# Kernel optimization log

Hardware: AMD Instinct MI355X
Metric: run time of the kernel (lower is better)

## Reference

```python
"""One inference step of a hybrid diffusion / flow-matching backbone (2 trunk layers).

The same parameters serve two request groups:
  (i)  context pass : x_prompt (BATCH, SEQ, D_MODEL) context tokens, modulated by c_ctx,
       reading only context tokens; produces y_prompt and the per-layer context tensors.
  (ii) denoising step: x_sample (DEC_BATCH, DEC_SEQ, D_MODEL) latent grid tokens
       (row = t // GRID_W, col = t % GRID_W), modulated by c (DEC_BATCH, D_MODEL), reading all
       latent tokens (bidirectionally) plus the cached context tensors of PAST_LEN tokens.

Layer pattern: layer 0 = [half SwiGLU] -> [GQA (qk-RMSNorm, 2-D axial rotary) || bidirectional
mLSTM] -> [half SwiGLU]; layer 1 = [half SwiGLU] -> [2-D neighbourhood attention (rel-pos bias)
|| sliding-window GQA with sink] -> [half SwiGLU]; final RMSNorm.

Returned tuple:
  y_prompt        (BATCH, SEQ, D_MODEL)
  y_sample        (DEC_BATCH, DEC_SEQ, D_MODEL)
  l0 attn keys    (BATCH, SEQ, KV_A, DH)
  l0 attn values  (BATCH, SEQ, KV_A, DH)
  l0 mLSTM C      (BATCH, 2, H_B, DH, DH)   [direction: 0 forward, 1 backward]
  l0 mLSTM n      (BATCH, 2, H_B, DH)
  l0 mLSTM m      (BATCH, 2, H_B)
  l1 NA keys      (BATCH, SEQ, H_C, DH)
  l1 NA values    (BATCH, SEQ, H_C, DH)
  l1 SWA keys     (BATCH, SEQ, KV_D, DH)
  l1 SWA values   (BATCH, SEQ, KV_D, DH)
The cache_/state_ inputs have the same layouts with leading dim DEC_BATCH and PAST_LEN tokens.
"""
import functools
import jax, jax.numpy as jnp
from jax import lax
import numpy as np

D_MODEL = 1024
BATCH = 32
SEQ = 256
DEPTH = 2
DEC_BATCH = 2
DEC_SEQ = 1024
PAST_LEN = 256

GRID_W = 64
DH = 64
H_A = 8
KV_A = 2
H_B = 8
H_C = 8
H_D = 8
KV_D = 2
D_MIX_EVEN = (H_A + H_B) * DH
D_MIX_ODD = (H_C + H_D) * DH
D_FF = 2816
ADA_CHUNKS = 9
QBLOCK = 128
MLSTM_CHUNK = 64
NA_KH = 8
NA_KW = 16
NA_SLAB = 2 * NA_KW
SWA_WIN = 128
ROPE_THETA = 10000.0
ROPE_FREQS = DH // 4
ATTN_SCALE = DH ** -0.5
NEG_INF = -1e30
EPS = 1e-6
EVEN_SIZES = (H_A * DH, KV_A * DH, KV_A * DH, H_B * DH, H_B * DH, H_B * DH, 4 * H_B, H_B * DH)
ODD_SIZES = (H_C * DH, H_C * DH, H_C * DH, H_D * DH, KV_D * DH, KV_D * DH)


def rms_norm(x, g):
    xf = x.astype(jnp.float32)
    y = xf * lax.rsqrt(jnp.mean(xf * xf, axis=-1, keepdims=True) + EPS)
    return (y * g.astype(jnp.float32)).astype(x.dtype)


def modulate(h, shift, scale):
    return h * (1 + scale) + shift


def adaln(cond, w, b):
    m = jax.nn.silu(cond) @ w + b
    m = m.reshape(-1, 1, ADA_CHUNKS, D_MODEL)
    return [m[:, :, i] for i in range(ADA_CHUNKS)]


def swiglu(h, w_in, w_out):
    g, u = jnp.split(h @ w_in, 2, axis=-1)
    return (jax.nn.silu(g) * u) @ w_out


def split_cols(p, sizes):
    return jnp.split(p, np.cumsum(sizes)[:-1].tolist(), axis=-1)


def axial_rope(L, dtype):
    t = jnp.arange(L)
    pos = jnp.stack([t // GRID_W, t % GRID_W], axis=-1).astype(jnp.float32)
    freqs = ROPE_THETA ** (-jnp.arange(ROPE_FREQS, dtype=jnp.float32) / ROPE_FREQS)
    ang = (pos[:, :, None] * freqs).reshape(L, 2 * ROPE_FREQS)
    return jnp.cos(ang)[:, None, :].astype(dtype), jnp.sin(ang)[:, None, :].astype(dtype)


def apply_rope(x, cos, sin):
    x1, x2 = jnp.split(x, 2, axis=-1)
    return jnp.concatenate([x1 * cos - x2 * sin, x2 * cos + x1 * sin], axis=-1)


def attend_dense(q, k, v, sink=None):
    """GQA over all given keys, swept in QBLOCK-query blocks. q (B,L,H,DH), k/v (B,S,KV,DH)."""
    B, L, H, dh = q.shape
    KV = k.shape[2]
    G = H // KV
    nb = L // QBLOCK
    qb = q.reshape(B, nb, QBLOCK, KV, G, dh).swapaxes(0, 1)

    def block(qblk):
        s = jnp.einsum('bqkgd,bskd->bkgqs', qblk, k).astype(jnp.float32) * ATTN_SCALE
        if sink is None:
            p = jax.nn.softmax(s, axis=-1)
        else:
            sk = jnp.broadcast_to(sink.astype(jnp.float32).reshape(KV, G, 1, 1), s.shape[:-1] + (1,))
            p = jax.nn.softmax(jnp.concatenate([sk, s], axis=-1), axis=-1)[..., 1:]
        return jnp.einsum('bkgqs,bskd->bqkgd', p.astype(v.dtype), v)

    o = lax.map(block, qb)
    return o.swapaxes(0, 1).reshape(B, L, H * dh)


def swa_latent(q, k, v, k_ctx, v_ctx, sink):
    """Latent queries: |t-s| <= SWA_WIN latent keys (banded blocks) + all context keys + sink."""
    B, L, H, dh = q.shape
    KV = k.shape[2]
    G = H // KV
    nb = L // QBLOCK
    span = QBLOCK + 2 * SWA_WIN
    pad = ((0, 0), (SWA_WIN, SWA_WIN), (0, 0), (0, 0))
    kidx = jnp.arange(nb)[:, None] * QBLOCK + jnp.arange(span)[None, :]
    kb = jnp.pad(k, pad)[:, kidx]
    vb = jnp.pad(v, pad)[:, kidx]
    qb = q.reshape(B, nb, QBLOCK, KV, G, dh)
    s_loc = jnp.einsum('bnqkgd,bnskd->bnkgqs', qb, kb).astype(jnp.float32) * ATTN_SCALE
    qpos = jnp.arange(L).reshape(nb, QBLOCK)
    kpos = kidx - SWA_WIN
    ok = ((kpos[:, None, :] >= 0) & (kpos[:, None, :] < L)
          & (jnp.abs(kpos[:, None, :] - qpos[:, :, None]) <= SWA_WIN))
    s_loc = jnp.where(ok[None, :, None, None], s_loc, NEG_INF)
    s_ctx = jnp.einsum('bnqkgd,bskd->bnkgqs', qb, k_ctx).astype(jnp.float32) * ATTN_SCALE
    sk = jnp.broadcast_to(sink.astype(jnp.float32).reshape(1, 1, KV, G, 1, 1), s_ctx.shape[:-1] + (1,))
    p = jax.nn.softmax(jnp.concatenate([sk, s_ctx, s_loc], axis=-1), axis=-1).astype(v.dtype)
    P = k_ctx.shape[1]
    o = (jnp.einsum('bnkgqs,bskd->bnqkgd', p[..., 1:1 + P], v_ctx)
         + jnp.einsum('bnkgqs,bnskd->bnqkgd', p[..., 1 + P:], vb))
    return o.reshape(B, L, H * dh)


def na_latent(q, k, v, k_ctx, v_ctx, rpb):
    """2-D neighbourhood attention (min(8,ROWS) x 16 clamped window) + all context keys.
    Queries grouped in blocks of one grid row x NA_KW columns; each block gathers a
    kh-row x NA_SLAB-column slab of keys/values, masked to each query's own window."""
    B, L, H, dh = q.shape
    rows = L // GRID_W
    kh = min(NA_KH, rows)
    ncb = GRID_W // NA_KW
    r = jnp.arange(rows)
    row_idx = jnp.clip(r - kh // 2, 0, rows - kh)[:, None] + jnp.arange(kh)[None, :]
    qcol = jnp.arange(GRID_W).reshape(ncb, NA_KW)
    col_idx = (jnp.clip(jnp.arange(ncb) * NA_KW - NA_KW // 2, 0, GRID_W - NA_SLAB)[:, None]
               + jnp.arange(NA_SLAB)[None, :])
    win_start = jnp.clip(qcol - NA_KW // 2, 0, GRID_W - NA_KW)
    col_ok = ((col_idx[:, None, :] >= win_start[..., None])
              & (col_idx[:, None, :] < win_start[..., None] + NA_KW))
    mask = jnp.broadcast_to(col_ok[:, :, None, :], (ncb, NA_KW, kh, NA_SLAB)).reshape(ncb, NA_KW, kh * NA_SLAB)
    gi = row_idx[:, None, :, None]
    gj = col_idx[None, :, None, :]
    kg = k.reshape(B, rows, GRID_W, H, dh)[:, gi, gj].reshape(B, rows, ncb, kh * NA_SLAB, H, dh)
    vg = v.reshape(B, rows, GRID_W, H, dh)[:, gi, gj].reshape(B, rows, ncb, kh * NA_SLAB, H, dh)
    qg = q.reshape(B, rows, ncb, NA_KW, H, dh)
    s_win = jnp.einsum('brnqhd,brnshd->brnhqs', qg, kg).astype(jnp.float32) * ATTN_SCALE
    dy = row_idx - r[:, None] + (NA_KH - 1)
    dx = jnp.clip(col_idx[:, None, :] - qcol[..., None] + (NA_KW - 1), 0, 2 * NA_KW - 2)
    bias = rpb.astype(jnp.float32)[:, dy[:, None, None, :, None], dx[None, :, :, None, :]]
    bias = bias.transpose(1, 2, 0, 3, 4, 5).reshape(rows, ncb, H, NA_KW, kh * NA_SLAB)
    s_win = jnp.where(mask[None, None, :, None], s_win + bias[None], NEG_INF)
    s_ctx = jnp.einsum('brnqhd,bshd->brnhqs', qg, k_ctx).astype(jnp.float32) * ATTN_SCALE
    p = jax.nn.softmax(jnp.concatenate([s_ctx, s_win], axis=-1), axis=-1).astype(v.dtype)
    P = k_ctx.shape[1]
    o = (jnp.einsum('brnhqs,bshd->brnqhd', p[..., :P], v_ctx)
         + jnp.einsum('brnhqs,brnshd->brnqhd', p[..., P:], vg))
    return o.reshape(B, L, H * dh)


def mlstm_scan(q, k, v, i_pre, f_pre, C0, n0, m0):
    """Chunkwise mLSTM, one direction. q,k,v (B,L,H,DH); gates (B,L,H); state C (B,H,DH,DH),
    n (B,H,DH), m (B,H) with true memory = exp(m) * C."""
    B, L, H, dh = q.shape
    nc = L // MLSTM_CHUNK
    f32 = jnp.float32

    def chunks(a):
        return a.astype(f32).reshape((B, nc, MLSTM_CHUNK) + a.shape[2:]).swapaxes(0, 1)

    xs = (chunks(q), chunks(k) * (dh ** -0.5), chunks(v), chunks(i_pre),
          chunks(jax.nn.log_sigmoid(f_pre.astype(f32))))
    tri = jnp.tril(jnp.ones((MLSTM_CHUNK, MLSTM_CHUNK), dtype=bool))

    def step(carry, xc):
        C, n, m = carry
        qc, kc, vc, li, lf = xc
        li = li.swapaxes(1, 2)
        b = jnp.cumsum(lf.swapaxes(1, 2), axis=-1)
        d = jnp.where(tri, b[..., :, None] - b[..., None, :] + li[..., None, :], -jnp.inf)
        inter = b + m[..., None]
        mt = jnp.maximum(inter, d.max(axis=-1))
        w = jnp.exp(d - mt[..., None]) * jnp.einsum('bthd,bshd->bhts', qc, kc)
        w_inter = jnp.exp(inter - mt)
        num = (jnp.einsum('bhts,bshd->bhtd', w, vc)
               + w_inter[..., None] * jnp.einsum('bthk,bhkv->bhtv', qc, C))
        den = w.sum(axis=-1) + w_inter * jnp.einsum('bthk,bhk->bht', qc, n)
        h = num / jnp.maximum(jnp.abs(den), jnp.exp(-mt))[..., None]
        b_last = b[..., -1]
        dec = b_last[..., None] - b + li
        m_new = jnp.maximum(b_last + m, dec.max(axis=-1))
        ws = jnp.exp(dec - m_new[..., None])
        wc = jnp.exp(b_last + m - m_new)
        C_new = wc[..., None, None] * C + jnp.einsum('bhs,bshk,bshv->bhkv', ws, kc, vc)
        n_new = wc[..., None] * n + jnp.einsum('bhs,bshk->bhk', ws, kc)
        return (C_new, n_new, m_new), h.swapaxes(1, 2)

    (C, n, m), hs = lax.scan(step, (C0.astype(f32), n0.astype(f32), m0.astype(f32)), xs)
    return hs.swapaxes(0, 1).reshape(B, L, H, dh), C, n, m


def mlstm_bidir(qb, kb, vb, gates, ob, head_g, C0, n0, m0):
    """Forward + backward mLSTM scans (separate gates), summed, head-RMSNorm, output gate."""
    B, L = qb.shape[:2]
    flip = lambda a: a[:, ::-1]
    hf, Cf, nf, mf = mlstm_scan(qb, kb, vb, gates[:, :, 0], gates[:, :, 1], C0[:, 0], n0[:, 0], m0[:, 0])
    hb, Cb, nb_, mb = mlstm_scan(flip(qb), flip(kb), flip(vb), flip(gates[:, :, 2]), flip(gates[:, :, 3]),
                                 C0[:, 1], n0[:, 1], m0[:, 1])
    h = (hf + flip(hb)).astype(qb.dtype)
    y = jax.nn.sigmoid(ob) * rms_norm(h, head_g.reshape(H_B, DH)).reshape(B, L, H_B * DH)
    return y, jnp.stack([Cf, Cb], axis=1), jnp.stack([nf, nb_], axis=1), jnp.stack([mf, mb], axis=1)


def even_project(h, w_in, qk_g, gate_b):
    B, L, _ = h.shape
    qa, ka, va, qb, kb, vb, gates, ob = split_cols(h @ w_in, EVEN_SIZES)
    qa = rms_norm(qa.reshape(B, L, H_A, DH), qk_g[0])
    ka = rms_norm(ka.reshape(B, L, KV_A, DH), qk_g[1])
    va = va.reshape(B, L, KV_A, DH)
    heads = lambda a: a.reshape(B, L, H_B, DH)
    gates = (gates + gate_b).reshape(B, L, 4, H_B)
    return qa, ka, va, heads(qb), heads(kb), heads(vb), gates, ob


def even_mixer_context(h, params):
    w_in, w_out, qk_g, gate_b, head_g = params
    B = h.shape[0]
    qa, ka, va, qb, kb, vb, gates, ob = even_project(h, w_in, qk_g, gate_b)
    ya = attend_dense(qa, ka, va)
    C0 = jnp.zeros((B, 2, H_B, DH, DH), jnp.float32)
    n0 = jnp.zeros((B, 2, H_B, DH), jnp.float32)
    m0 = jnp.zeros((B, 2, H_B), jnp.float32)
    yb, C, n, m = mlstm_bidir(qb, kb, vb, gates, ob, head_g, C0, n0, m0)
    return jnp.concatenate([ya, yb], axis=-1) @ w_out, (ka, va, C, n, m)


def even_mixer_latent(h, params, cache):
    w_in, w_out, qk_g, gate_b, head_g = params
    k_ctx, v_ctx, C0, n0, m0 = cache
    L = h.shape[1]
    qa, ka, va, qb, kb, vb, gates, ob = even_project(h, w_in, qk_g, gate_b)
    cos, sin = axial_rope(L, qa.dtype)
    qa, ka = apply_rope(qa, cos, sin), apply_rope(ka, cos, sin)
    ya = attend_dense(qa, jnp.concatenate([k_ctx.astype(ka.dtype), ka], axis=1),
                      jnp.concatenate([v_ctx.astype(va.dtype), va], axis=1))
    yb = mlstm_bidir(qb, kb, vb, gates, ob, head_g, C0, n0, m0)[0]
    return jnp.concatenate([ya, yb], axis=-1) @ w_out, ()


def odd_project(h, w_in):
    B, L, _ = h.shape
    qc, kc, vc, qd, kd, vd = split_cols(h @ w_in, ODD_SIZES)
    c_heads = lambda a: a.reshape(B, L, H_C, DH)
    return (c_heads(qc), c_heads(kc), c_heads(vc), qd.reshape(B, L, H_D, DH),
            kd.reshape(B, L, KV_D, DH), vd.reshape(B, L, KV_D, DH))


def odd_mixer_context(h, params):
    w_in, w_out, rpb, sink = params
    qc, kc, vc, qd, kd, vd = odd_project(h, w_in)
    yc = attend_dense(qc, kc, vc)
    yd = attend_dense(qd, kd, vd, sink)
    return jnp.concatenate([yc, yd], axis=-1) @ w_out, (kc, vc, kd, vd)


def odd_mixer_latent(h, params, cache):
    w_in, w_out, rpb, sink = params
    kc_ctx, vc_ctx, kd_ctx, vd_ctx = cache
    L = h.shape[1]
    qc, kc, vc, qd, kd, vd = odd_project(h, w_in)
    yc = na_latent(qc, kc, vc, kc_ctx.astype(kc.dtype), vc_ctx.astype(vc.dtype), rpb)
    cos, sin = axial_rope(L, qd.dtype)
    yd = swa_latent(apply_rope(qd, cos, sin), apply_rope(kd, cos, sin), vd,
                    kd_ctx.astype(kd.dtype), vd_ctx.astype(vd.dtype), sink)
    return jnp.concatenate([yc, yd], axis=-1) @ w_out, ()


def trunk_layer(x, mod, norm_g, f1_in, f1_out, f2_in, f2_out, mixer):
    sh1, sc1, g1, sh2, sc2, g2, sh3, sc3, g3 = mod
    x = x + 0.5 * g1 * swiglu(modulate(rms_norm(x, norm_g[0]), sh1, sc1), f1_in, f1_out)
    mo, st = mixer(modulate(rms_norm(x, norm_g[1]), sh2, sc2))
    x = x + g2 * mo
    x = x + 0.5 * g3 * swiglu(modulate(rms_norm(x, norm_g[2]), sh3, sc3), f2_in, f2_out)
    return x, st


def setup_inputs(seed: int = 0) -> dict:
    key = jax.random.key(seed)
    ks = iter(list(jax.random.split(key, 80)))

    def rnd(shape, scale, offset=0.0):
        return offset + scale * jax.random.normal(next(ks), shape, jnp.float32)

    D = D_MODEL
    inp = {}
    inp['x_prompt'] = rnd((BATCH, SEQ, D), 1.0)
    inp['x_sample'] = rnd((DEC_BATCH, DEC_SEQ, D), 1.0)
    inp['cache_l0_attn_k'] = rnd((DEC_BATCH, PAST_LEN, KV_A, DH), 1.0)
    inp['cache_l0_attn_v'] = rnd((DEC_BATCH, PAST_LEN, KV_A, DH), 1.0)
    inp['state_l0_mlstm_C'] = rnd((DEC_BATCH, 2, H_B, DH, DH), 0.3)
    inp['state_l0_mlstm_n'] = rnd((DEC_BATCH, 2, H_B, DH), 0.3)
    inp['state_l0_mlstm_m'] = rnd((DEC_BATCH, 2, H_B), 1.0)
    inp['cache_l1_na_k'] = rnd((DEC_BATCH, PAST_LEN, H_C, DH), 1.0)
    inp['cache_l1_na_v'] = rnd((DEC_BATCH, PAST_LEN, H_C, DH), 1.0)
    inp['cache_l1_swa_k'] = rnd((DEC_BATCH, PAST_LEN, KV_D, DH), 1.0)
    inp['cache_l1_swa_v'] = rnd((DEC_BATCH, PAST_LEN, KV_D, DH), 1.0)
    inp['c'] = rnd((DEC_BATCH, D), 1.0)
    inp['c_ctx'] = rnd((D,), 1.0)
    inp['norm_final'] = rnd((D,), 0.05, 1.0)
    for l, (p_in, d_mix) in enumerate(((sum(EVEN_SIZES), D_MIX_EVEN), (sum(ODD_SIZES), D_MIX_ODD))):
        inp[f'ada_w_l{l}'] = rnd((D, ADA_CHUNKS * D), 0.5 * D ** -0.5)
        inp[f'ada_b_l{l}'] = rnd((ADA_CHUNKS * D,), 0.1)
        inp[f'norm_l{l}'] = rnd((3, D), 0.05, 1.0)
        inp[f'ffn1_in_l{l}'] = rnd((D, 2 * D_FF), D ** -0.5)
        inp[f'ffn1_out_l{l}'] = rnd((D_FF, D), D_FF ** -0.5)
        inp[f'ffn2_in_l{l}'] = rnd((D, 2 * D_FF), D ** -0.5)
        inp[f'ffn2_out_l{l}'] = rnd((D_FF, D), D_FF ** -0.5)
        inp[f'mix_in_l{l}'] = rnd((D, p_in), D ** -0.5)
        inp[f'mix_out_l{l}'] = rnd((d_mix, D), d_mix ** -0.5)
        if l == 0:
            inp['qk_norm_l0'] = rnd((2, DH), 0.05, 1.0)
            inp['gate_bias_l0'] = jnp.concatenate([rnd((H_B,), 0.1, -1.0), rnd((H_B,), 0.1, 3.0),
                                                   rnd((H_B,), 0.1, -1.0), rnd((H_B,), 0.1, 3.0)])
            inp['head_norm_l0'] = rnd((H_B * DH,), 0.05, 1.0)
        else:
            inp['rpb_l1'] = rnd((H_C, 2 * NA_KH - 1, 2 * NA_KW - 1), 0.1)
            inp['sink_l1'] = rnd((H_D,), 0.5)
    return inp


def reference(x_prompt, x_sample, cache_l0_attn_k, cache_l0_attn_v, state_l0_mlstm_C, state_l0_mlstm_n,
              state_l0_mlstm_m, cache_l1_na_k, cache_l1_na_v, cache_l1_swa_k, cache_l1_swa_v, c, c_ctx,
              norm_final,
              ada_w_l0, ada_b_l0, norm_l0, ffn1_in_l0, ffn1_out_l0, ffn2_in_l0, ffn2_out_l0,
              mix_in_l0, mix_out_l0, qk_norm_l0, gate_bias_l0, head_norm_l0,
              ada_w_l1, ada_b_l1, norm_l1, ffn1_in_l1, ffn1_out_l1, ffn2_in_l1, ffn2_out_l1,
              mix_in_l1, mix_out_l1, rpb_l1, sink_l1):
    common = ((ada_w_l0, ada_b_l0, norm_l0, ffn1_in_l0, ffn1_out_l0, ffn2_in_l0, ffn2_out_l0),
              (ada_w_l1, ada_b_l1, norm_l1, ffn1_in_l1, ffn1_out_l1, ffn2_in_l1, ffn2_out_l1))
    mixers = ((mix_in_l0, mix_out_l0, qk_norm_l0, gate_bias_l0, head_norm_l0),
              (mix_in_l1, mix_out_l1, rpb_l1, sink_l1))
    caches = ((cache_l0_attn_k, cache_l0_attn_v, state_l0_mlstm_C, state_l0_mlstm_n, state_l0_mlstm_m),
              (cache_l1_na_k, cache_l1_na_v, cache_l1_swa_k, cache_l1_swa_v))
    xp, xs = x_prompt, x_sample
    ctx_states = []
    for l in range(DEPTH):
        ada_w, ada_b, norm_g, f1_in, f1_out, f2_in, f2_out = common[l]
        even = l % 2 == 0
        ctx_mixer = functools.partial(even_mixer_context if even else odd_mixer_context, params=mixers[l])
        lat_mixer = functools.partial(even_mixer_latent if even else odd_mixer_latent,
                                      params=mixers[l], cache=caches[l])
        xp, st = trunk_layer(xp, adaln(c_ctx, ada_w, ada_b), norm_g, f1_in, f1_out, f2_in, f2_out, ctx_mixer)
        xs, _ = trunk_layer(xs, adaln(c, ada_w, ada_b), norm_g, f1_in, f1_out, f2_in, f2_out, lat_mixer)
        ctx_states.append(st)
    y_prompt = rms_norm(xp, norm_final)
    y_sample = rms_norm(xs, norm_final)
    (k0, v0, C0, n0, m0), (kc1, vc1, kd1, vd1) = ctx_states
    return (y_prompt, y_sample, k0, v0, C0, n0, m0, kc1, vc1, kd1, vd1)
```

## Files before the change

kernel.hip:

```cpp
#include <hip/hip_runtime.h>
#include <hip/hip_cooperative_groups.h>
#include <cstdio>
namespace cg = cooperative_groups;

#ifndef REP_MASK
#define REP_MASK 0
#endif
#ifndef SINGLE_LAUNCH
#define SINGLE_LAUNCH 1
#endif

typedef unsigned short u16;
typedef __attribute__((ext_vector_type(8))) short bf16x8;
typedef __attribute__((ext_vector_type(4))) float f32x4;
typedef __attribute__((ext_vector_type(4))) unsigned u32x4;
#define LAS __attribute__((address_space(3)))

constexpr int D = 1024, NCTX = 8192, MTOK = 10240;
constexpr int DFF = 2816, NFF = 5632;
constexpr int P0N = 2848, P0P = 3072, P1N = 2304;
constexpr int PSTR = 2944;
constexpr float EPS = 1e-6f;

enum { I_XP = 0, I_XS, I_C0K, I_C0V, I_SC, I_SN, I_SM, I_NAK, I_NAV, I_SWK, I_SWV, I_C, I_CCTX, I_NF,
       I_L0 = 14, I_L1 = 26 };
enum { L_ADAW = 0, L_ADAB, L_NORM, L_F1I, L_F1O, L_F2I, L_F2O, L_MI, L_MO, L_X0, L_X1, L_X2 };

constexpr size_t O_X = 0, O_K0 = 10485760, O_V0 = 11534336, O_C = 12582912, O_N = 14680064, O_M = 14712832,
                 O_KC1 = 14713344, O_VC1 = 18907648, O_KD1 = 23101952, O_VD1 = 24150528;

constexpr size_t SZ_WIN = (size_t)NFF * D * 2;
constexpr size_t SZ_WOUT = (size_t)D * DFF * 2;
constexpr size_t OFF_WIN = 0;
constexpr size_t OFF_WOUT = OFF_WIN + 4 * SZ_WIN;
constexpr size_t OFF_WMI0 = OFF_WOUT + 4 * SZ_WOUT;
constexpr size_t OFF_WMI1 = OFF_WMI0 + (size_t)P0P * D * 2;
constexpr size_t OFF_WMO = OFF_WMI1 + (size_t)P1N * D * 2;
constexpr size_t OFF_MOD = OFF_WMO + 2 * (size_t)D * D * 2;
constexpr size_t OFF_ROPE = OFF_MOD + 2 * 3 * 9216 * 4;
constexpr size_t OFF_CTR = OFF_ROPE + 2 * 1024 * 32 * 4;
constexpr size_t OFF_BAR = OFF_CTR + 256;
constexpr size_t OFF_XN = OFF_BAR + 16384 - 256;
constexpr size_t OFF_YMIX = OFF_XN + (size_t)MTOK * D * 2;
constexpr size_t OFF_HP = OFF_YMIX + (size_t)MTOK * D * 2;
constexpr size_t OFF_GATES = OFF_HP + (size_t)MTOK * PSTR * 2;
constexpr size_t OFF_STC = OFF_GATES + (size_t)MTOK * 32 * 4;
constexpr size_t OFF_STN = OFF_STC + (size_t)2560 * 4096 * 4;
constexpr size_t OFF_STM = OFF_STN + (size_t)2560 * 64 * 4;
constexpr size_t WS_TOTAL = OFF_STM + 2560 * 4;

constexpr int TS = 68;
constexpr int TILE_F = 64 * TS;
constexpr int SMEM_BYTES = 8 * TILE_F * 4 + 4096;
constexpr int NTH = 512;
constexpr int DYN_LDS = SMEM_BYTES + 32;

struct Params {
  const float* in[37];
  float* out;
  char* ws;
};
typedef const __attribute__((address_space(4))) Params* CP;

__device__ __forceinline__ int get_tid() { int t = threadIdx.x; asm volatile("" : "+v"(t)); return t; }
__device__ __forceinline__ u16 f2bf(float f) {
  unsigned u = __float_as_uint(f);
  u += 0x7fffu + ((u >> 16) & 1u);
  return (u16)(u >> 16);
}
__device__ __forceinline__ unsigned pack2(float a, float b) { return (unsigned)f2bf(a) | ((unsigned)f2bf(b) << 16); }
__device__ __forceinline__ float bflo(unsigned x) { return __uint_as_float(x << 16); }
__device__ __forceinline__ float bfhi(unsigned x) { return __uint_as_float(x & 0xffff0000u); }
__device__ __forceinline__ float grp16_sum(float v) {
  v += __shfl_xor(v, 1); v += __shfl_xor(v, 2); v += __shfl_xor(v, 4); v += __shfl_xor(v, 8); return v;
}
__device__ __forceinline__ float grp16_max(float v) {
  v = fmaxf(v, __shfl_xor(v, 1)); v = fmaxf(v, __shfl_xor(v, 2)); v = fmaxf(v, __shfl_xor(v, 4)); v = fmaxf(v, __shfl_xor(v, 8)); return v;
}
__device__ __forceinline__ float wave_sum(float v) {
  for (int o = 32; o; o >>= 1) v += __shfl_xor(v, o);
  return v;
}
__device__ __forceinline__ float wave_max(float v) {
  for (int o = 32; o; o >>= 1) v = fmaxf(v, __shfl_xor(v, o));
  return v;
}
__device__ __forceinline__ float wave_scan_add(float v, int lane) {
  for (int o = 1; o < 64; o <<= 1) { float t = __shfl_up(v, o); if (lane >= o) v += t; }
  return v;
}
__device__ __forceinline__ float wave_scan_max(float v, int lane) {
  for (int o = 1; o < 64; o <<= 1) { float t = __shfl_up(v, o); if (lane >= o) v = fmaxf(v, t); }
  return v;
}
__device__ __forceinline__ int cond_of(int row) { return row < NCTX ? 0 : 1 + ((row - NCTX) >> 10); }
__device__ __forceinline__ float sigmoidf_(float x) { return 1.f / (1.f + expf(-x)); }
__device__ __forceinline__ float logsigmoidf_(float x) { return fminf(x, 0.f) - log1pf(expf(-fabsf(x))); }

__device__ void conv_tile(const float* __restrict__ W, int K, int N, u16* __restrict__ Wt, int perm, int kt, int nt, float* T, int t, bool valid) {
  {
    int r = t >> 4, c4 = t & 15;
    int c = c4 * 4;
    int src;
    if (perm == 1) src = ((nt & 3) < 2 ? 0 : DFF) + (nt >> 2) * 128 + (nt & 1) * 64 + c;
    else if (perm == 2) {
      int bj = (nt & 3) >> 1, wc = (nt & 1) * 2 + (c >> 5), w = c & 31;
      src = (nt >> 2) * 256 + wc * 64 + bj * 32 + w;
    } else src = nt * 64 + c;
    bool ok = valid && (src < N);
#pragma unroll
    for (int ps = 0; ps < 4; ++ps) {
      int k = r + ps * 16;
      float4 v = make_float4(0.f, 0.f, 0.f, 0.f);
      if (ok) v = *(const float4*)(W + (size_t)(kt * 64 + k) * N + src);
      float* tt = T + k * 65 + c;
      tt[0] = v.x; tt[1] = v.y; tt[2] = v.z; tt[3] = v.w;
    }
  }
  __syncthreads();
  if (valid) {
    int n = t >> 2, kp = t & 3;
    unsigned o[8];
#pragma unroll
    for (int i = 0; i < 8; ++i) {
      float a = T[(kp * 16 + 2 * i) * 65 + n], b = T[(kp * 16 + 2 * i + 1) * 65 + n];
      o[i] = pack2(a, b);
    }
    uint4* dst = (uint4*)(Wt + (size_t)(nt * 64 + n) * K + kt * 64 + kp * 16);
    dst[0] = make_uint4(o[0], o[1], o[2], o[3]);
    dst[1] = make_uint4(o[4], o[5], o[6], o[7]);
  }
  __syncthreads();
}

__device__ void adaln_unit(CP p, int u, float* sm, int t, bool valid) {
  int l = u / 144, cg_ = u % 144;
  if (!valid) { l = 0; cg_ = 0; }
  const float* W = p->in[(l ? I_L1 : I_L0) + L_ADAW];
  const float* B = p->in[(l ? I_L1 : I_L0) + L_ADAB];
  float* sc = sm;
  float* red = sm + 3072;
  for (int i = t; i < 3072; i += 256) {
    int cnd = i >> 10, k = i & 1023;
    float v = (cnd == 0) ? p->in[I_CCTX][k] : p->in[I_C][(cnd - 1) * 1024 + k];
    sc[i] = v / (1.f + expf(-v));
  }
  __syncthreads();
  int kp = t >> 4, c4 = t & 15;
  float acc[3][4];
#pragma unroll
  for (int a = 0; a < 3; ++a)
#pragma unroll
    for (int e = 0; e < 4; ++e) acc[a][e] = 0.f;
  for (int kk = 0; kk < 64; ++kk) {
    int k = kp * 64 + kk;
    float4 w = *(const float4*)(W + (size_t)k * 9216 + cg_ * 64 + c4 * 4);
#pragma unroll
    for (int a = 0; a < 3; ++a) {
      float s = sc[a * 1024 + k];
      acc[a][0] += s * w.x; acc[a][1] += s * w.y; acc[a][2] += s * w.z; acc[a][3] += s * w.w;
    }
  }
#pragma unroll
  for (int a = 0; a < 3; ++a)
#pragma unroll
    for (int e = 0; e < 4; ++e) red[(kp * 3 + a) * 64 + c4 * 4 + e] = acc[a][e];
  __syncthreads();
  if (valid && t < 192) {
    int a = t >> 6, col = t & 63;
    float s = 0.f;
    for (int q = 0; q < 16; ++q) s += red[(q * 3 + a) * 64 + col];
    s += B[cg_ * 64 + col];
    float* mod = (float*)(p->ws + OFF_MOD);
    mod[(l * 3 + a) * 9216 + cg_ * 64 + col] = s;
  }
  __syncthreads();
}

__device__ __forceinline__ void prep_phase(CP p, float* sm) {
  const int tid = get_tid(), half = tid >> 8, t = tid & 255;
  float* smh = sm + half * 8192;
  constexpr int U_CONV = 10304, U_ADA = 288, U_ROPE = 64, U_COPY = 320;
  for (int ub = blockIdx.x * 2; ub < U_CONV; ub += gridDim.x * 2) {
    int u = ub + half;
    bool valid = u < U_CONV;
    if (!valid) u = 0;
    const float* W; u16* Wt; int K, N, perm, tt, ntn;
    if (u < 5632) {
      int mi = u / 1408; tt = u % 1408;
      int l = mi >> 1, f = mi & 1;
      W = p->in[(l ? I_L1 : I_L0) + (f ? L_F2I : L_F1I)];
      Wt = (u16*)(p->ws + OFF_WIN + mi * SZ_WIN);
      K = 1024; N = NFF; perm = 1; ntn = 88;
    } else if (u < 8448) {
      int v = u - 5632; int mi = v / 704; tt = v % 704;
      int l = mi >> 1, f = mi & 1;
      W = p->in[(l ? I_L1 : I_L0) + (f ? L_F2O : L_F1O)];
      Wt = (u16*)(p->ws + OFF_WOUT + mi * SZ_WOUT);
      K = DFF; N = 1024; perm = 0; ntn = 16;
    } else if (u < 9216) {
      tt = u - 8448; W = p->in[I_L0 + L_MI]; Wt = (u16*)(p->ws + OFF_WMI0); K = 1024; N = P0N; perm = 2; ntn = 48;
    } else if (u < 9792) {
      tt = u - 9216; W = p->in[I_L1 + L_MI]; Wt = (u16*)(p->ws + OFF_WMI1); K = 1024; N = P1N; perm = 2; ntn = 36;
    } else {
      int v = u - 9792; int l = v / 256; tt = v % 256;
      W = p->in[(l ? I_L1 : I_L0) + L_MO]; Wt = (u16*)(p->ws + OFF_WMO + (size_t)l * D * D * 2); K = 1024; N = 1024; perm = 0; ntn = 16;
    }
    int nt = tt % ntn, kt = tt / ntn;
    conv_tile(W, K, N, Wt, perm, kt, nt, smh, t, valid);
  }
  for (int ub = blockIdx.x * 2; ub < U_ADA; ub += gridDim.x * 2) {
    int u = ub + half;
    adaln_unit(p, u, smh, t, u < U_ADA);
  }
  for (int u = blockIdx.x; u < U_ROPE; u += gridDim.x) {
    int e = u * 512 + tid;
    int tk = e >> 5, i = e & 31;
    float pos = (i < 16) ? (float)(tk >> 6) : (float)(tk & 63);
    float fr = powf(10000.f, -(float)(i & 15) / 16.f);
    float ang = pos * fr;
    float* rc = (float*)(p->ws + OFF_ROPE);
    rc[e] = cosf(ang);
    rc[32768 + e] = sinf(ang);
  }
  for (int v = blockIdx.x; v < U_COPY; v += gridDim.x) {
    float4* dst = (float4*)(p->out + O_X);
#pragma unroll 4
    for (int i = 0; i < 16; ++i) {
      size_t idx = (size_t)v * 8192 + i * 512 + tid;
      float4 val = (idx < (size_t)NCTX * 256) ? ((const float4*)p->in[I_XP])[idx] : ((const float4*)p->in[I_XS])[idx - (size_t)NCTX * 256];
      dst[idx] = val;
    }
  }
}

__device__ __forceinline__ void norm_phase(CP p, int l, int which) {
  const int tid = get_tid(), lane = tid & 63, w = tid >> 6;
  float* x = p->out + O_X;
  const float* mod = (const float*)(p->ws + OFF_MOD);
  u16* xn = (u16*)(p->ws + OFF_XN);
  for (int row = blockIdx.x * 8 + w; row < MTOK; row += gridDim.x * 8) {
    float4* xr = (float4*)(x + (size_t)row * D);
    float4 v[4];
    float ss = 0.f;
#pragma unroll
    for (int i = 0; i < 4; ++i) {
      v[i] = xr[lane + i * 64];
      ss += v[i].x * v[i].x + v[i].y * v[i].y + v[i].z * v[i].z + v[i].w * v[i].w;
    }
    ss = wave_sum(ss);
    float rstd = rsqrtf(ss * (1.f / 1024.f) + EPS);
    if (which == 3) {
      const float4* g = (const float4*)p->in[I_NF];
#pragma unroll
      for (int i = 0; i < 4; ++i) {
        float4 gg = g[lane + i * 64];
        float4 o = make_float4(v[i].x * rstd * gg.x, v[i].y * rstd * gg.y, v[i].z * rstd * gg.z, v[i].w * rstd * gg.w);
        xr[lane + i * 64] = o;
      }
    } else {
      const float4* g = (const float4*)(p->in[(l ? I_L1 : I_L0) + L_NORM] + which * 1024);
      const float* mb = mod + (l * 3 + cond_of(row)) * 9216;
      const float4* sh = (const float4*)(mb + (3 * which) * 1024);
      const float4* sc = (const float4*)(mb + (3 * which + 1) * 1024);
#pragma unroll
      for (int i = 0; i < 4; ++i) {
        int q = lane + i * 64;
        float4 gg = g[q], s1 = sh[q], s2 = sc[q];
        float a = (v[i].x * rstd * gg.x) * (1.f + s2.x) + s1.x;
        float b = (v[i].y * rstd * gg.y) * (1.f + s2.y) + s1.y;
        float c = (v[i].z * rstd * gg.z) * (1.f + s2.z) + s1.z;
        float d = (v[i].w * rstd * gg.w) * (1.f + s2.w) + s1.w;
        uint2 o = make_uint2(pack2(a, b), pack2(c, d));
        *(uint2*)(xn + (size_t)row * D + q * 4) = o;
      }
    }
  }
}

enum { EPI_SWIGLU = 0, EPI_RESID = 1, EPI_MIX0 = 2, EPI_MIX1 = 3 };
constexpr int BM = 256, BK = 64, HALF = 128, HT = HALF * BK, NXCD = 8, WGM = 8;

__device__ __forceinline__ int lds_byte(int r, int c) {
  int st = (r >> 4) * 2 + (c >> 5), rr = r & 15, cc = c & 31, ob = rr * 64 + cc * 2;
  return st * 1024 + (ob ^ (((ob >> 9) & 1) << 5));
}
__device__ __forceinline__ void stage_rc(int b, int& R, int& C) {
  int st = b / 1024, sb = b % 1024, swz = sb ^ (((sb >> 9) & 1) << 5);
  R = (st >> 1) * 16 + swz / 64; C = (st & 1) * 32 + (swz % 64) / 2;
}

template <int EPI>
__device__ __forceinline__ void gemm256_tile(CP p, const u16* A, const u16* Bt, const int K,
                                             const int brow, const int bcol, int l, int gchunk, float coef, u16* shm, const int tid) {
#define SAI(b, h) ((b) * 2 + (h))
#define SBI(b, h) (4 + (b) * 2 + (h))
#define STAGE(PI, BASE, br, kt) do { \
    const char* _gb = (const char*)(BASE) + ((long)(br) * K + (long)(kt) * BK) * 2; \
    char* _lp = (char*)shm + (PI) * (HT * 2) + wave_lds; \
    __builtin_amdgcn_global_load_lds((const unsigned*)(_gb + voff0), (LAS unsigned*)(_lp), 16, 0, 0); \
    __builtin_amdgcn_global_load_lds((const unsigned*)(_gb + (long)K * 128 + voff0), (LAS unsigned*)(_lp + 8192), 16, 0, 0); } while (0)
#define LDA(dst, PI) do { unsigned _o = sw_ + a_uni; asm volatile("" : "+v"(_o)); _o &= 0x23F0u; \
    _Pragma("unroll") for (int m = 0; m < 4; ++m) _Pragma("unroll") for (int k = 0; k < 2; ++k) \
      dst[m][k] = *reinterpret_cast<const bf16x8*>((const char*)shm + (PI) * (HT * 2) + m * 2048 + k * 1024 + _o); } while (0)
#define LDB(dst, PI) do { unsigned _o = sw_ + b_uni; asm volatile("" : "+v"(_o)); _o &= 0x33F0u; \
    _Pragma("unroll") for (int n = 0; n < 2; ++n) _Pragma("unroll") for (int k = 0; k < 2; ++k) \
      dst[n][k] = *reinterpret_cast<const bf16x8*>((const char*)shm + (PI) * (HT * 2) + n * 2048 + k * 1024 + _o); } while (0)
#define MMA(ai, bj, At_, Bt_) do { __builtin_amdgcn_s_setprio(1); \
    _Pragma("unroll") for (int m = 0; m < 4; ++m) _Pragma("unroll") for (int n = 0; n < 2; ++n) _Pragma("unroll") for (int k = 0; k < 2; ++k) \
      acc[ai][bj][m][n] = __builtin_amdgcn_mfma_f32_16x16x32_bf16(At_[m][k], Bt_[n][k], acc[ai][bj][m][n], 0, 0, 0); \
    __builtin_amdgcn_s_setprio(0); } while (0)
#define WAIT_V(n) asm volatile("s_waitcnt vmcnt(" #n ")" ::: "memory")
#define WAIT_L(n) asm volatile("s_waitcnt lgkmcnt(" #n ")" ::: "memory")
#define BAR __builtin_amdgcn_s_barrier()
#define SCHED __builtin_amdgcn_sched_barrier(0)
  const int wid = __builtin_amdgcn_readfirstlane(tid >> 6), lane = tid & 63, wr = wid >> 2, wc = wid & 3, fr = lane & 15, fq = lane >> 4;
  const int wave_lds = (wid & 7) * 1024;
  unsigned voff0;
  { int r_, c_; stage_rc(tid * 16, r_, c_); voff0 = (unsigned)(r_ * K + c_) * 2u; }
  const unsigned sw_ = (unsigned)((fr * 64 + fq * 16) ^ ((((fr * 64 + fq * 16) >> 9) & 1) << 5));
  const unsigned a_uni = (unsigned)(wr * 8192), b_uni = (unsigned)(wc * 4096);
  f32x4 acc[2][2][4][2];
#pragma unroll
  for (int a = 0; a < 2; ++a)
#pragma unroll
    for (int b = 0; b < 2; ++b)
#pragma unroll
      for (int m = 0; m < 4; ++m)
#pragma unroll
        for (int n = 0; n < 2; ++n) acc[a][b][m][n] = (f32x4){0.f, 0.f, 0.f, 0.f};
  bf16x8 At[4][2], B0[2][2], B1[2][2];
  const int nt = K / BK;
  WAIT_V(0);
  __syncthreads();
  STAGE(SBI(0, 0), Bt, bcol, 0); STAGE(SAI(0, 0), A, brow, 0);
  STAGE(SBI(0, 1), Bt, bcol + HALF, 0); STAGE(SAI(0, 1), A, brow + HALF, 0);
  if (wr == 1) BAR;
  WAIT_V(4); BAR;
  STAGE(SBI(1, 0), Bt, bcol, 1); STAGE(SAI(1, 0), A, brow, 1); STAGE(SBI(1, 1), Bt, bcol + HALF, 1);
  WAIT_V(6); BAR;
  for (int t = 0; t < nt - 2; t += 2) {
    LDB(B0, SBI(0, 0)); SCHED; LDA(At, SAI(0, 0)); STAGE(SAI(1, 1), A, brow + HALF, t + 1);
    WAIT_L(8); BAR; WAIT_L(0); MMA(0, 0, At, B0); BAR; SCHED;
    LDB(B1, SBI(0, 1)); STAGE(SBI(0, 0), Bt, bcol, t + 2);
    BAR; WAIT_L(0); MMA(0, 1, At, B1); BAR;
    LDA(At, SAI(0, 1)); STAGE(SAI(0, 0), A, brow, t + 2);
    BAR; WAIT_L(0); MMA(1, 0, At, B0); BAR; SCHED;
    STAGE(SBI(0, 1), Bt, bcol + HALF, t + 2);
    WAIT_V(6); BAR; MMA(1, 1, At, B1); BAR;
    LDB(B0, SBI(1, 0)); SCHED; LDA(At, SAI(1, 0)); STAGE(SAI(0, 1), A, brow + HALF, t + 2);
    WAIT_L(8); BAR; WAIT_L(0); MMA(0, 0, At, B0); BAR; SCHED;
    LDB(B1, SBI(1, 1)); STAGE(SBI(1, 0), Bt, bcol, t + 3);
    BAR; WAIT_L(0); MMA(0, 1, At, B1); BAR;
    LDA(At, SAI(1, 1)); STAGE(SAI(1, 0), A, brow, t + 3);
    BAR; WAIT_L(0); MMA(1, 0, At, B0); BAR; SCHED;
    STAGE(SBI(1, 1), Bt, bcol + HALF, t + 3);
    WAIT_V(6); BAR; MMA(1, 1, At, B1); BAR;
  }
  { LDB(B0, SBI(0, 0)); LDA(At, SAI(0, 0)); STAGE(SAI(1, 1), A, brow + HALF, nt - 1);
    BAR; WAIT_L(0); MMA(0, 0, At, B0); BAR;
    LDB(B1, SBI(0, 1)); BAR; WAIT_L(0); MMA(0, 1, At, B1); BAR;
    LDA(At, SAI(0, 1)); WAIT_V(4); BAR; WAIT_L(0); MMA(1, 0, At, B0); MMA(1, 1, At, B1); BAR; }
  { LDB(B0, SBI(1, 0)); LDA(At, SAI(1, 0)); WAIT_V(2); BAR; WAIT_L(0); MMA(0, 0, At, B0); BAR;
    LDB(B1, SBI(1, 1)); WAIT_V(0); BAR; WAIT_L(0); MMA(0, 1, At, B1); BAR;
    LDA(At, SAI(1, 1)); BAR; WAIT_L(0); MMA(1, 0, At, B0); MMA(1, 1, At, B1); BAR; }
  if (wr == 0) BAR;
#undef SAI
#undef SBI
#undef STAGE
#undef LDA
#undef LDB
#undef MMA
#undef WAIT_V
#undef WAIT_L
#undef BAR
#undef SCHED
  if (EPI == EPI_SWIGLU) {
    u16* H = (u16*)(p->ws + OFF_HP);
    const int hc0 = (bcol >> 1) + wc * 32 + fr;
#pragma unroll
    for (int ai = 0; ai < 2; ++ai)
#pragma unroll
      for (int m = 0; m < 4; ++m)
#pragma unroll
        for (int j = 0; j < 4; ++j) {
          int row = brow + ai * 128 + wr * 64 + m * 16 + fq * 4 + j;
#pragma unroll
          for (int n = 0; n < 2; ++n) {
            float g = acc[ai][0][m][n][j], u = acc[ai][1][m][n][j];
            float h = g / (1.f + __expf(-g)) * u;
            H[(size_t)row * DFF + hc0 + n * 16] = f2bf(h);
          }
        }
  } else if (EPI == EPI_RESID) {
    float* x = p->out + O_X;
    const float* mod = (const float*)(p->ws + OFF_MOD);
#pragma unroll
    for (int ai = 0; ai < 2; ++ai)
#pragma unroll
      for (int m = 0; m < 4; ++m)
#pragma unroll
        for (int j = 0; j < 4; ++j) {
          int row = brow + ai * 128 + wr * 64 + m * 16 + fq * 4 + j;
          const float* gp = mod + (l * 3 + cond_of(row)) * 9216 + gchunk * 1024;
#pragma unroll
          for (int bj = 0; bj < 2; ++bj)
#pragma unroll
            for (int n = 0; n < 2; ++n) {
              int col = bcol + bj * 128 + wc * 32 + n * 16 + fr;
              size_t idx = (size_t)row * D + col;
              x[idx] = x[idx] + coef * gp[col] * acc[ai][bj][m][n][j];
            }
        }
  } else {
    u16* proj = (u16*)(p->ws + OFF_HP);
    const bool isctx = brow < NCTX;
    const int c0 = bcol + wc * 64;
    const float* rc = (const float*)(p->ws + OFF_ROPE);
    bool do_norm = false, do_rope = false;
    const float* ng = nullptr;
    float* o32 = nullptr; int ostr = 0;
    bool elementwise = false;
    if (EPI == EPI_MIX0) {
      if (c0 < 512) { do_norm = true; ng = p->in[I_L0 + L_X0]; do_rope = !isctx; }
      else if (c0 < 640) { do_norm = true; ng = p->in[I_L0 + L_X0] + 64; do_rope = !isctx; if (isctx) { o32 = p->out + O_K0 + (c0 - 512); ostr = 128; } }
      else if (c0 < 768) { if (isctx) { o32 = p->out + O_V0 + (c0 - 640); ostr = 128; } }
      else if (c0 >= 2304) elementwise = true;
    } else {
      if (c0 < 512) {}
      else if (c0 < 1024) { if (isctx) { o32 = p->out + O_KC1 + (c0 - 512); ostr = 512; } }
      else if (c0 < 1536) { if (isctx) { o32 = p->out + O_VC1 + (c0 - 1024); ostr = 512; } }
      else if (c0 < 2048) { do_rope = !isctx; }
      else if (c0 < 2176) { do_rope = !isctx; if (isctx) { o32 = p->out + O_KD1 + (c0 - 2048); ostr = 128; } }
      else { if (isctx) { o32 = p->out + O_VD1 + (c0 - 2176); ostr = 128; } }
    }
    if (elementwise) {
      float* gates = (float*)(p->ws + OFF_GATES);
      const float* gb = p->in[I_L0 + L_X1];
#pragma unroll
      for (int ai = 0; ai < 2; ++ai)
#pragma unroll
        for (int m = 0; m < 4; ++m)
#pragma unroll
          for (int j = 0; j < 4; ++j) {
            int row = brow + ai * 128 + wr * 64 + m * 16 + fq * 4 + j;
#pragma unroll
            for (int bj = 0; bj < 2; ++bj)
#pragma unroll
              for (int n = 0; n < 2; ++n) {
                int col = c0 + bj * 32 + n * 16 + fr;
                float v = acc[ai][bj][m][n][j];
                if (col < 2336) gates[(size_t)row * 32 + (col - 2304)] = v + gb[col - 2304];
                else if (col < P0N) proj[(size_t)row * PSTR + col] = f2bf(v);
              }
          }
    } else {
#pragma unroll
      for (int ai = 0; ai < 2; ++ai)
#pragma unroll
        for (int m = 0; m < 4; ++m)
#pragma unroll
          for (int j = 0; j < 4; ++j) {
            int row = brow + ai * 128 + wr * 64 + m * 16 + fq * 4 + j;
            float v0 = acc[ai][0][m][0][j], v1 = acc[ai][0][m][1][j], v2 = acc[ai][1][m][0][j], v3 = acc[ai][1][m][1][j];
            if (do_norm) {
              float ss = v0 * v0 + v1 * v1 + v2 * v2 + v3 * v3;
              ss = grp16_sum(ss);
              float rstd = rsqrtf(ss * (1.f / 64.f) + EPS);
              v0 = v0 * rstd * ng[fr]; v1 = v1 * rstd * ng[16 + fr]; v2 = v2 * rstd * ng[32 + fr]; v3 = v3 * rstd * ng[48 + fr];
            }
            if (do_rope) {
              int tk = (row - NCTX) & 1023;
              float ca = rc[tk * 32 + fr], sa = rc[32768 + tk * 32 + fr];
              float cb = rc[tk * 32 + 16 + fr], sb = rc[32768 + tk * 32 + 16 + fr];
              float a0 = v0 * ca - v2 * sa, a2 = v2 * ca + v0 * sa;
              float a1 = v1 * cb - v3 * sb, a3 = v3 * cb + v1 * sb;
              v0 = a0; v1 = a1; v2 = a2; v3 = a3;
            }
            u16* pr = proj + (size_t)row * PSTR + c0 + fr;
            pr[0] = f2bf(v0); pr[16] = f2bf(v1); pr[32] = f2bf(v2); pr[48] = f2bf(v3);
            if (o32) {
              float* o = o32 + (size_t)row * ostr + fr;
              o[0] = v0; o[16] = v1; o[32] = v2; o[48] = v3;
            }
          }
    }
  }
}

template <int EPI>
__device__ __forceinline__ void gemm_phase(CP p, const u16* A, const u16* Bt, int K, int nN, int l, int gchunk, float coef, u16* smem) {
  const int tid = get_tid();
  const int nM = MTOK / BM, nwg = nM * nN;
  for (int t = blockIdx.x; t < nwg; t += gridDim.x) {
    int wgid = t;
    { int q = nwg / NXCD, r = nwg % NXCD, xcd = wgid % NXCD, off = wgid / NXCD;
      wgid = (xcd < r ? xcd * (q + 1) : r * (q + 1) + (xcd - r) * q) + off; }
    int nig = WGM * nN, gid = wgid / nig, fm = gid * WGM, gsz = min(nM - fm, WGM);
    int pm = fm + ((wgid % nig) % gsz), pn = (wgid % nig) / gsz;
    gemm256_tile<EPI>(p, A, Bt, K, pm * BM, pn * BM, l, gchunk, coef, smem, tid);
  }
}

__device__ __forceinline__ void load_tile_bf16(float* dst, const u16* src, long rstride, float scale, int tid) {
  int r = tid >> 2, part = tid & 3;
  const uint4* s = (const uint4*)(src + (long)r * rstride + part * 16);
  uint4 a = s[0], b = s[1];
  float4* d = (float4*)(dst + r * TS + part * 16);
  d[0] = make_float4(bflo(a.x) * scale, bfhi(a.x) * scale, bflo(a.y) * scale, bfhi(a.y) * scale);
  d[1] = make_float4(bflo(a.z) * scale, bfhi(a.z) * scale, bflo(a.w) * scale, bfhi(a.w) * scale);
  d[2] = make_float4(bflo(b.x) * scale, bfhi(b.x) * scale, bflo(b.y) * scale, bfhi(b.y) * scale);
  d[3] = make_float4(bflo(b.z) * scale, bfhi(b.z) * scale, bflo(b.w) * scale, bfhi(b.w) * scale);
}
__device__ __forceinline__ void load_tile_f32(float* dst, const float* src, long rstride, int tid) {
  int r = tid >> 2, part = tid & 3;
  const float4* s = (const float4*)(src + (long)r * rstride + part * 16);
  float4* d = (float4*)(dst + r * TS + part * 16);
  d[0] = s[0]; d[1] = s[1]; d[2] = s[2]; d[3] = s[3];
}
__device__ __forceinline__ void qk_micro(const float* Qs, const float* Ks, int ty, int tx, float s[4][4]) {
#pragma unroll
  for (int i = 0; i < 4; ++i)
#pragma unroll
    for (int j = 0; j < 4; ++j) s[i][j] = 0.f;
#pragma unroll 2
  for (int d4 = 0; d4 < 16; ++d4) {
    float4 q[4], k[4];
#pragma unroll
    for (int i = 0; i < 4; ++i) q[i] = *(const float4*)(Qs + (ty * 4 + i) * TS + d4 * 4);
#pragma unroll
    for (int j = 0; j < 4; ++j) k[j] = *(const float4*)(Ks + (tx + 16 * j) * TS + d4 * 4);
#pragma unroll
    for (int i = 0; i < 4; ++i)
#pragma unroll
      for (int j = 0; j < 4; ++j)
        s[i][j] += q[i].x * k[j].x + q[i].y * k[j].y + q[i].z * k[j].z + q[i].w * k[j].w;
  }
}
__device__ __forceinline__ void pv_micro(const float* Ps, const float* Vs, int ty, int tx, float o[4][4]) {
#pragma unroll 2
  for (int s4 = 0; s4 < 16; ++s4) {
    float4 pp[4], v[4];
#pragma unroll
    for (int i = 0; i < 4; ++i) pp[i] = *(const float4*)(Ps + (ty * 4 + i) * TS + s4 * 4);
#pragma unroll
    for (int q = 0; q < 4; ++q) v[q] = *(const float4*)(Vs + (s4 * 4 + q) * TS + tx * 4);
#pragma unroll
    for (int i = 0; i < 4; ++i) {
      o[i][0] += pp[i].x * v[0].x + pp[i].y * v[1].x + pp[i].z * v[2].x + pp[i].w * v[3].x;
      o[i][1] += pp[i].x * v[0].y + pp[i].y * v[1].y + pp[i].z * v[2].y + pp[i].w * v[3].y;
      o[i][2] += pp[i].x * v[0].z + pp[i].y * v[1].z + pp[i].z * v[2].z + pp[i].w * v[3].z;
      o[i][3] += pp[i].x * v[0].w + pp[i].y * v[1].w + pp[i].z * v[2].w + pp[i].w * v[3].w;
    }
  }
}

struct AttnDesc {
  int qrow0, qcol, ocol;
  const float* ck; const float* cv; int cstride; int nctx;
  int krow0, nloc, kcol, vcol;
  int mode;
  int a0;
  int r0;
  const float* rpb;
  float sink; int has_sink;
};

constexpr int AS_ = 72;
__device__ __forceinline__ void attn_item(CP p, const AttnDesc& d, float* sm) {
  const int tid = get_tid(), w = tid >> 6, lane = tid & 63, fr = lane & 15, fq = lane >> 4, half = w >> 2;
  const u16* proj = (const u16*)(p->ws + OFF_HP);
  u16* Ks = (u16*)sm;
  u16* Vt = Ks + 64 * AS_;
  u16* Ps = Vt + 64 * AS_ + w * (16 * AS_);
  bf16x8 qf[2];
  {
    const u16* qp = proj + (size_t)(d.qrow0 + w * 16 + fr) * PSTR + d.qcol + fq * 8;
    qf[0] = *(const bf16x8*)(qp);
    qf[1] = *(const bf16x8*)(qp + 32);
  }
  float m_i[4], l_i[4];
  f32x4 o[4];
#pragma unroll
  for (int j = 0; j < 4; ++j) {
    m_i[j] = d.has_sink ? d.sink : -1e30f;
    l_i[j] = (d.has_sink && fr == 0) ? 1.f : 0.f;
  }
#pragma unroll
  for (int n = 0; n < 4; ++n) o[n] = (f32x4){0.f, 0.f, 0.f, 0.f};
  const int ntiles = d.nctx + d.nloc;
  const int lrow = tid >> 3, lc8 = tid & 7;
  float4 kf0, kf1, vf0, vf1;
  u32x4 kq, vq;
  auto issue = [&](int tile) {
    if (tile < d.nctx) {
      const size_t off = (size_t)(tile * 64 + lrow) * d.cstride + lc8 * 8;
      kf0 = *(const float4*)(d.ck + off); kf1 = *(const float4*)(d.ck + off + 4);
      vf0 = *(const float4*)(d.cv + off); vf1 = *(const float4*)(d.cv + off + 4);
    } else {
      const u16* base = proj + (size_t)(d.krow0 + (tile - d.nctx) * 64 + lrow) * PSTR + lc8 * 8;
      kq = *(const u32x4*)(base + d.kcol);
      vq = *(const u32x4*)(base + d.vcol);
    }
  };
  issue(0);
  for (int tile = 0; tile < ntiles; ++tile) {
    __syncthreads();
    if (tile < d.nctx) {
      kq = (u32x4){pack2(kf0.x, kf0.y), pack2(kf0.z, kf0.w), pack2(kf1.x, kf1.y), pack2(kf1.z, kf1.w)};
      vq = (u32x4){pack2(vf0.x, vf0.y), pack2(vf0.z, vf0.w), pack2(vf1.x, vf1.y), pack2(vf1.z, vf1.w)};
    }
    *(u32x4*)(Ks + lrow * AS_ + lc8 * 8) = kq;
    {
      u16* vt = Vt + (lc8 * 8) * AS_ + lrow;
      vt[0 * AS_] = (u16)(vq.x & 0xffff); vt[1 * AS_] = (u16)(vq.x >> 16);
      vt[2 * AS_] = (u16)(vq.y & 0xffff); vt[3 * AS_] = (u16)(vq.y >> 16);
      vt[4 * AS_] = (u16)(vq.z & 0xffff); vt[5 * AS_] = (u16)(vq.z >> 16);
      vt[6 * AS_] = (u16)(vq.w & 0xffff); vt[7 * AS_] = (u16)(vq.w >> 16);
    }
    __syncthreads();
    if (tile + 1 < ntiles) issue(tile + 1);
    const int lt = tile - d.nctx;
    f32x4 sacc[4];
#pragma unroll
    for (int n = 0; n < 4; ++n) sacc[n] = (f32x4){0.f, 0.f, 0.f, 0.f};
#pragma unroll
    for (int ks = 0; ks < 2; ++ks)
#pragma unroll
      for (int n = 0; n < 4; ++n) {
        bf16x8 kb = *(const bf16x8*)(Ks + (n * 16 + fr) * AS_ + ks * 32 + fq * 8);
        sacc[n] = __builtin_amdgcn_mfma_f32_16x16x32_bf16(qf[ks], kb, sacc[n], 0, 0, 0);
      }
    float sv[4][4];
#pragma unroll
    for (int n = 0; n < 4; ++n)
#pragma unroll
      for (int j = 0; j < 4; ++j) sv[j][n] = sacc[n][j] * 0.125f;
    if (lt >= 0 && d.mode == 1) {
      const int rq = d.a0 + half;
      const int kr = d.r0 + lt;
      const int rq0 = min(max(rq - 4, 0), 8);
      const bool rowok = (kr >= rq0) && (kr < rq0 + 8);
      const int dy = min(max(kr - rq + 7, 0), 14);
      const float* rp = d.rpb + dy * 31;
#pragma unroll
      for (int j = 0; j < 4; ++j) {
        int qc = (w & 3) * 16 + fq * 4 + j;
        int ws = min(max(qc - 8, 0), 48);
#pragma unroll
        for (int n = 0; n < 4; ++n) {
          int kc = n * 16 + fr;
          bool ok = rowok && (kc >= ws) && (kc < ws + 16);
          int dx = min(max(kc - qc + 15, 0), 30);
          sv[j][n] = ok ? sv[j][n] + rp[dx] : -1e30f;
        }
      }
    } else if (lt >= 0 && d.mode == 2) {
      const int off = d.a0 + lt * 64 - half * 64;
#pragma unroll
      for (int j = 0; j < 4; ++j)
#pragma unroll
        for (int n = 0; n < 4; ++n) {
          int dd = off + (n * 16 + fr) - ((w & 3) * 16 + fq * 4 + j);
          bool ok = (dd <= 128) && (dd >= -128);
          sv[j][n] = ok ? sv[j][n] : -1e30f;
        }
    }
#pragma unroll
    for (int j = 0; j < 4; ++j) {
      float mx = fmaxf(fmaxf(sv[j][0], sv[j][1]), fmaxf(sv[j][2], sv[j][3]));
      mx = grp16_max(mx);
      float mn = fmaxf(m_i[j], mx);
      float alpha = __expf(m_i[j] - mn);
      float rs = 0.f;
#pragma unroll
      for (int n = 0; n < 4; ++n) {
        float pj = __expf(sv[j][n] - mn);
        rs += pj;
        Ps[(fq * 4 + j) * AS_ + n * 16 + fr] = f2bf(pj);
      }
      l_i[j] = l_i[j] * alpha + rs;
      m_i[j] = mn;
#pragma unroll
      for (int n = 0; n < 4; ++n) o[n][j] *= alpha;
    }
    __builtin_amdgcn_wave_barrier();
#pragma unroll
    for (int ks = 0; ks < 2; ++ks) {
      bf16x8 pa = *(const bf16x8*)(Ps + fr * AS_ + ks * 32 + fq * 8);
#pragma unroll
      for (int n = 0; n < 4; ++n) {
        bf16x8 vb = *(const bf16x8*)(Vt + (n * 16 + fr) * AS_ + ks * 32 + fq * 8);
        o[n] = __builtin_amdgcn_mfma_f32_16x16x32_bf16(pa, vb, o[n], 0, 0, 0);
      }
    }
    __builtin_amdgcn_wave_barrier();
  }
  u16* ymix = (u16*)(p->ws + OFF_YMIX);
#pragma unroll
  for (int j = 0; j < 4; ++j) {
    float inv = 1.f / grp16_sum(l_i[j]);
    u16* yp = ymix + (size_t)(d.qrow0 + w * 16 + fq * 4 + j) * D + d.ocol + fr;
#pragma unroll
    for (int n = 0; n < 4; ++n) yp[n * 16] = f2bf(o[n][j] * inv);
  }
}

__device__ __forceinline__ int st_slot(int isctx, int b, int dir, int head, int cc) {
  int ch = (b * 2 + dir) * 8 + head;
  return isctx ? (ch * 4 + cc) : (2048 + ch * 16 + cc);
}

__device__ __forceinline__ void mlstm_state_item(CP p, int isctx, int b, int head, float* sm) {
  const int tid = get_tid(), dir = tid >> 8, t = tid & 255, ty = t >> 4, tx = t & 15, lane = t & 63;
  const u16* proj = (const u16*)(p->ws + OFF_HP);
  const float* gates = (const float*)(p->ws + OFF_GATES);
  float* stC = (float*)(p->ws + OFF_STC);
  float* stn = (float*)(p->ws + OFF_STN);
  float* stm = (float*)(p->ws + OFF_STM);
  float* Ks = sm + (dir * 2) * TILE_F; float* Vs = sm + (dir * 2 + 1) * TILE_F;
  float* sws = sm + 8 * TILE_F + dir * 256;
  float* sn = sws + 64;
  float* ssc = sn + 64;
  const int nc = isctx ? 4 : 16, L = isctx ? 256 : 1024;
  const int seq0 = isctx ? b * 256 : NCTX + b * 1024;
  float c[4][4];
  float m;
  __syncthreads();
  if (isctx) {
#pragma unroll
    for (int i = 0; i < 4; ++i)
#pragma unroll
      for (int j = 0; j < 4; ++j) c[i][j] = 0.f;
    if (t < 64) sn[t] = 0.f;
    m = 0.f;
  } else {
    int ch = (b * 2 + dir) * 8 + head;
    const float* C0 = p->in[I_SC] + (size_t)ch * 4096;
#pragma unroll
    for (int i = 0; i < 4; ++i) {
      float4 v = *(const float4*)(C0 + (ty * 4 + i) * 64 + tx * 4);
      c[i][0] = v.x; c[i][1] = v.y; c[i][2] = v.z; c[i][3] = v.w;
    }
    if (t < 64) sn[t] = p->in[I_SN][ch * 64 + t];
    m = p->in[I_SM][ch];
  }
  for (int cc = 0; cc < nc; ++cc) {
    __syncthreads();
    const int slot = st_slot(isctx, b, dir, head, cc);
#pragma unroll
    for (int i = 0; i < 4; ++i)
      *(float4*)(stC + (size_t)slot * 4096 + (ty * 4 + i) * 64 + tx * 4) = make_float4(c[i][0], c[i][1], c[i][2], c[i][3]);
    if (t < 64) stn[slot * 64 + t] = sn[t];
    if (t == 0) stm[slot] = m;
    const int tok0 = dir ? (L - 1 - cc * 64) : cc * 64;
    const long rs = dir ? -(long)PSTR : (long)PSTR;
    const u16* base = proj + (size_t)(seq0 + tok0) * PSTR;
    load_tile_bf16(Ks, base + 1280 + head * 64, rs, 0.125f, t);
    load_tile_bf16(Vs, base + 1792 + head * 64, rs, 1.f, t);
    if (t < 64) {
      int tr = seq0 + (dir ? tok0 - lane : tok0 + lane);
      float li = gates[(size_t)tr * 32 + (dir * 2) * 8 + head];
      float fp = gates[(size_t)tr * 32 + (dir * 2 + 1) * 8 + head];
      float lf = logsigmoidf_(fp);
      float bb = wave_scan_add(lf, lane);
      float a = li - bb;
      float amax = wave_max(a);
      float blast = __shfl(bb, 63);
      float mnew = blast + fmaxf(m, amax);
      sws[lane] = expf(blast + a - mnew);
      if (lane == 0) { ssc[0] = expf(blast + m - mnew); ssc[1] = mnew; }
    }
    __syncthreads();
    const float wc = ssc[0];
    m = ssc[1];
#pragma unroll
    for (int i = 0; i < 4; ++i)
#pragma unroll
      for (int j = 0; j < 4; ++j) c[i][j] *= wc;
    float nacc = 0.f;
#pragma unroll 4
    for (int s = 0; s < 64; ++s) {
      float w = sws[s];
      float4 kk = *(const float4*)(Ks + s * TS + ty * 4);
      float4 vv = *(const float4*)(Vs + s * TS + tx * 4);
      float k0 = kk.x * w, k1 = kk.y * w, k2 = kk.z * w, k3 = kk.w * w;
      c[0][0] += k0 * vv.x; c[0][1] += k0 * vv.y; c[0][2] += k0 * vv.z; c[0][3] += k0 * vv.w;
      c[1][0] += k1 * vv.x; c[1][1] += k1 * vv.y; c[1][2] += k1 * vv.z; c[1][3] += k1 * vv.w;
      c[2][0] += k2 * vv.x; c[2][1] += k2 * vv.y; c[2][2] += k2 * vv.z; c[2][3] += k2 * vv.w;
      c[3][0] += k3 * vv.x; c[3][1] += k3 * vv.y; c[3][2] += k3 * vv.z; c[3][3] += k3 * vv.w;
      if (t < 64) nacc += w * Ks[s * TS + t];
    }
    if (t < 64) sn[t] = wc * sn[t] + nacc;
  }
  __syncthreads();
  if (isctx) {
    int ch = (b * 2 + dir) * 8 + head;
    float* Co = p->out + O_C + (size_t)ch * 4096;
#pragma unroll
    for (int i = 0; i < 4; ++i)
      *(float4*)(Co + (ty * 4 + i) * 64 + tx * 4) = make_float4(c[i][0], c[i][1], c[i][2], c[i][3]);
    if (t < 64) p->out[O_N + ch * 64 + t] = sn[t];
    if (t == 0) p->out[O_M + ch] = m;
  }
}

__device__ __forceinline__ void mlstm_out_item(CP p, int isctx, int b, int head, int c, float* sm) {
  const int tid = get_tid(), dir = tid >> 8, t = tid & 255, ty = t >> 4, tx = t & 15, lane = t & 63;
  const u16* proj = (const u16*)(p->ws + OFF_HP);
  const float* gates = (const float*)(p->ws + OFF_GATES);
  const float* stC = (const float*)(p->ws + OFF_STC);
  const float* stn = (const float*)(p->ws + OFF_STN);
  const float* stm = (const float*)(p->ws + OFF_STM);
  float* Qs = sm + (dir * 4) * TILE_F; float* KCs = Qs + TILE_F; float* Vs = Qs + 2 * TILE_F; float* Ws = Qs + 3 * TILE_F;
  float* Ws1 = sm + 7 * TILE_F;
  float* sa = sm + 8 * TILE_F + dir * 256;
  float* sM = sa + 64;
  float* sb = sM + 64;
  float* sn = sb + 64;
  const int nc = isctx ? 4 : 16;
  const int mb = (isctx ? b * 256 : NCTX + b * 1024) + c * 64;
  const int cc = dir ? nc - 1 - c : c;
  const int slot = st_slot(isctx, b, dir, head, cc);
  const float m0 = stm[slot];
  __syncthreads();
  const long rs = dir ? -(long)PSTR : (long)PSTR;
  const u16* base = proj + (size_t)(mb + (dir ? 63 : 0)) * PSTR;
  load_tile_bf16(Qs, base + 768 + head * 64, rs, 1.f, t);
  load_tile_bf16(KCs, base + 1280 + head * 64, rs, 0.125f, t);
  load_tile_bf16(Vs, base + 1792 + head * 64, rs, 1.f, t);
  if (t < 64) {
    int tr = mb + (dir ? 63 - lane : lane);
    float li = gates[(size_t)tr * 32 + (dir * 2) * 8 + head];
    float fp = gates[(size_t)tr * 32 + (dir * 2 + 1) * 8 + head];
    float lf = logsigmoidf_(fp);
    float bb = wave_scan_add(lf, lane);
    float a = li - bb;
    float pm = wave_scan_max(a, lane);
    sa[lane] = a; sM[lane] = fmaxf(m0, pm); sb[lane] = bb;
    sn[lane] = stn[slot * 64 + lane];
  }
  __syncthreads();
  float hd[4][4];
  {
    float s[4][4];
    qk_micro(Qs, KCs, ty, tx, s);
    float rsum[4];
#pragma unroll
    for (int i = 0; i < 4; ++i) {
      int tq = ty * 4 + i;
      float Mt = sM[tq];
      float r = 0.f;
#pragma unroll
      for (int j = 0; j < 4; ++j) {
        int sidx = tx + 16 * j;
        float w = (sidx <= tq) ? expf(sa[sidx] - Mt) * s[i][j] : 0.f;
        Ws[tq * TS + sidx] = w;
        r += w;
      }
      rsum[i] = grp16_sum(r);
    }
    __syncthreads();
    load_tile_f32(KCs, stC + (size_t)slot * 4096, 64, t);
    __syncthreads();
    float num[4][4], qc[4][4];
#pragma unroll
    for (int i = 0; i < 4; ++i)
#pragma unroll
      for (int j = 0; j < 4; ++j) { num[i][j] = 0.f; qc[i][j] = 0.f; }
    pv_micro(Ws, Vs, ty, tx, num);
    pv_micro(Qs, KCs, ty, tx, qc);
#pragma unroll
    for (int i = 0; i < 4; ++i) {
      int tq = ty * 4 + i;
      float4 q4 = *(const float4*)(Qs + tq * TS + tx * 4);
      float4 n4 = *(const float4*)(sn + tx * 4);
      float qn = q4.x * n4.x + q4.y * n4.y + q4.z * n4.z + q4.w * n4.w;
      qn = grp16_sum(qn);
      float Mt = sM[tq];
      float wi = expf(m0 - Mt);
      float den = rsum[i] + wi * qn;
      float mt = sb[tq] + Mt;
      float dn = fmaxf(fabsf(den), expf(-mt));
      float inv = 1.f / dn;
#pragma unroll
      for (int j = 0; j < 4; ++j) hd[i][j] = (num[i][j] + wi * qc[i][j]) * inv;
    }
  }
  __syncthreads();
  if (dir == 1) {
#pragma unroll
    for (int i = 0; i < 4; ++i)
      *(float4*)(Ws1 + (63 - (ty * 4 + i)) * TS + tx * 4) = make_float4(hd[i][0], hd[i][1], hd[i][2], hd[i][3]);
  }
  __syncthreads();
  if (dir == 0) {
    const float* hg = p->in[I_L0 + L_X2] + head * 64 + tx * 4;
    u16* ymix = (u16*)(p->ws + OFF_YMIX);
#pragma unroll
    for (int i = 0; i < 4; ++i) {
      float4 v = *(const float4*)(Ws1 + (ty * 4 + i) * TS + tx * 4);
      float h0 = hd[i][0] + v.x, h1 = hd[i][1] + v.y, h2 = hd[i][2] + v.z, h3 = hd[i][3] + v.w;
      float ss = h0 * h0 + h1 * h1 + h2 * h2 + h3 * h3;
      ss = grp16_sum(ss);
      float rstd = rsqrtf(ss * (1.f / 64.f) + EPS);
      int tr = mb + ty * 4 + i;
      uint2 ob = *(const uint2*)(proj + (size_t)tr * PSTR + 2336 + head * 64 + tx * 4);
      float y0 = sigmoidf_(bflo(ob.x)) * (h0 * rstd * hg[0]);
      float y1 = sigmoidf_(bfhi(ob.x)) * (h1 * rstd * hg[1]);
      float y2 = sigmoidf_(bflo(ob.y)) * (h2 * rstd * hg[2]);
      float y3 = sigmoidf_(bfhi(ob.y)) * (h3 * rstd * hg[3]);
      *(uint2*)(ymix + (size_t)tr * D + 512 + head * 64 + tx * 4) = make_uint2(pack2(y0, y1), pack2(y2, y3));
    }
  }
}

__device__ __forceinline__ int next_item(int* ctr, int* s_item) {
  __syncthreads();
  if (get_tid() == 0) *s_item = atomicAdd(ctr, 1);
  __syncthreads();
  return *s_item;
}

__device__ __forceinline__ void mix0_phase_a(CP p, float* sm, int* s_item, int coff) {
  int* ctr = (int*)(p->ws + OFF_CTR) + 0 + coff;
  for (;;) {
    int it = next_item(ctr, s_item);
    if (it >= 912) break;
    if (it >= 128 && it < 144) {
      int v = it - 128; int b = v >> 3, head = v & 7;
      mlstm_state_item(p, 0, b, head, sm);
    } else if (it >= 656) {
      int v = it - 656; int b = v >> 3, head = v & 7;
      mlstm_state_item(p, 1, b, head, sm);
    } else {
      AttnDesc d;
      d.mode = 0; d.a0 = 0; d.r0 = 0; d.rpb = nullptr; d.sink = 0.f; d.has_sink = 0;
      if (it < 128) {
        int b = it >> 6, h = (it >> 3) & 7, qb = it & 7;
        d.qrow0 = NCTX + b * 1024 + qb * 128; d.qcol = h * 64; d.ocol = h * 64;
        d.ck = p->in[I_C0K] + (size_t)b * 256 * 128 + (h >> 2) * 64; d.cv = p->in[I_C0V] + (size_t)b * 256 * 128 + (h >> 2) * 64;
        d.cstride = 128; d.nctx = 4;
        d.krow0 = NCTX + b * 1024; d.nloc = 16; d.kcol = 512 + (h >> 2) * 64; d.vcol = 640 + (h >> 2) * 64;
      } else {
        int v = it - 144; int b = v >> 4, h = (v >> 1) & 7, qb = v & 1;
        d.qrow0 = b * 256 + qb * 128; d.qcol = h * 64; d.ocol = h * 64;
        d.ck = nullptr; d.cv = nullptr; d.cstride = 0; d.nctx = 0;
        d.krow0 = b * 256; d.nloc = 4; d.kcol = 512 + (h >> 2) * 64; d.vcol = 640 + (h >> 2) * 64;
      }
      attn_item(p, d, sm);
    }
  }
}

__device__ __forceinline__ void mix0_phase_b(CP p, float* sm, int* s_item, int coff) {
  int* ctr = (int*)(p->ws + OFF_CTR) + 1 + coff;
  for (;;) {
    int it = next_item(ctr, s_item);
    if (it >= 1280) break;
    if (it < 256) {
      int b = it >> 7, head = (it >> 4) & 7, c = it & 15;
      mlstm_out_item(p, 0, b, head, c, sm);
    } else {
      int v = it - 256; int b = v >> 5, head = (v >> 2) & 7, c = v & 3;
      mlstm_out_item(p, 1, b, head, c, sm);
    }
  }
}

__device__ __forceinline__ void mix1_phase(CP p, float* sm, int* s_item, int coff) {
  int* ctr = (int*)(p->ws + OFF_CTR) + 2 + coff;
  const float* sink = p->in[I_L1 + L_X1];
  for (;;) {
    int it = next_item(ctr, s_item);
    if (it >= 1280) break;
    AttnDesc d;
    d.mode = 0; d.a0 = 0; d.r0 = 0; d.rpb = nullptr; d.sink = 0.f; d.has_sink = 0;
    if (it < 128) {
      int b = it >> 6, h = (it >> 3) & 7, r = (it & 7) * 2;
      int r0 = min(max(r - 4, 0), 8);
      int r1 = min(max(r + 1 - 4, 0), 8) + 8;
      d.qrow0 = NCTX + b * 1024 + r * 64; d.qcol = h * 64; d.ocol = h * 64;
      d.ck = p->in[I_NAK] + (size_t)b * 256 * 512 + h * 64; d.cv = p->in[I_NAV] + (size_t)b * 256 * 512 + h * 64;
      d.cstride = 512; d.nctx = 4;
      d.krow0 = NCTX + b * 1024 + r0 * 64; d.nloc = r1 - r0; d.kcol = 512 + h * 64; d.vcol = 1024 + h * 64;
      d.mode = 1; d.a0 = r; d.r0 = r0; d.rpb = p->in[I_L1 + L_X0] + h * 15 * 31;
    } else if (it < 256) {
      int v = it - 128; int b = v >> 6, h = (v >> 3) & 7, qb = v & 7;
      int t0 = qb * 128;
      int s0 = max(t0 - 128, 0);
      int s1 = min(t0 + 256, 1024);
      d.qrow0 = NCTX + b * 1024 + t0; d.qcol = 1536 + h * 64; d.ocol = 512 + h * 64;
      d.ck = p->in[I_SWK] + (size_t)b * 256 * 128 + (h >> 2) * 64; d.cv = p->in[I_SWV] + (size_t)b * 256 * 128 + (h >> 2) * 64;
      d.cstride = 128; d.nctx = 4;
      d.krow0 = NCTX + b * 1024 + s0; d.nloc = (s1 - s0) >> 6; d.kcol = 2048 + (h >> 2) * 64; d.vcol = 2176 + (h >> 2) * 64;
      d.mode = 2; d.a0 = s0 - t0;
      d.sink = sink[h]; d.has_sink = 1;
    } else if (it < 768) {
      int v = it - 256; int b = v >> 4, h = (v >> 1) & 7, qb = v & 1;
      d.qrow0 = b * 256 + qb * 128; d.qcol = h * 64; d.ocol = h * 64;
      d.ck = nullptr; d.cv = nullptr; d.cstride = 0; d.nctx = 0;
      d.krow0 = b * 256; d.nloc = 4; d.kcol = 512 + h * 64; d.vcol = 1024 + h * 64;
    } else {
      int v = it - 768; int b = v >> 4, h = (v >> 1) & 7, qb = v & 1;
      d.qrow0 = b * 256 + qb * 128; d.qcol = 1536 + h * 64; d.ocol = 512 + h * 64;
      d.ck = nullptr; d.cv = nullptr; d.cstride = 0; d.nctx = 0;
      d.krow0 = b * 256; d.nloc = 4; d.kcol = 2048 + (h >> 2) * 64; d.vcol = 2176 + (h >> 2) * 64;
      d.sink = sink[h]; d.has_sink = 1;
    }
    attn_item(p, d, sm);
  }
}

#define XB_TMO      128
#define XB_XCNT(j)  (256  + 64 * (j))
#define XB_XSUB(j)  (1280 + 64 * (j))
#define XB_XGEN(j)  (2304 + 64 * (j))
#define XB_TOP      3328
#define XB_TOPGEN   3392
#define XCD_BAR_WORDS 3456
#define XB_SPIN_CAP (1u << 22)
__device__ __forceinline__ unsigned xb_ld(unsigned* p) { return __hip_atomic_load(p, __ATOMIC_RELAXED, __HIP_MEMORY_SCOPE_AGENT); }
__device__ __forceinline__ unsigned xb_add(unsigned* p, unsigned v) { return __hip_atomic_fetch_add(p, v, __ATOMIC_RELAXED, __HIP_MEMORY_SCOPE_AGENT); }
__device__ __forceinline__ unsigned xb_xcc_id() { return (unsigned)__builtin_amdgcn_s_getreg((3 << 11) | 20) & 0xFu; }
#define XB_SPIN(cond, bar) do { unsigned _sp = 0; while (cond) { __builtin_amdgcn_s_sleep(1); \
    if ((++_sp & 255u) == 0u) { if (xb_ld(&(bar)[XB_TMO])) break; if (_sp > XB_SPIN_CAP) { atomicAdd(&(bar)[XB_TMO], 1u); break; } } } } while (0)
struct XcdBarrier { unsigned* bar; unsigned x; volatile LAS unsigned* st; };
__device__ __forceinline__ XcdBarrier xcd_barrier_post(unsigned* bar, volatile LAS unsigned* st) {
  XcdBarrier b; b.bar = bar; b.x = xb_xcc_id(); b.st = st;
  if (threadIdx.x == 0) (void)xb_add(&bar[XB_XCNT(b.x)], 1u);
  return b;
}
__device__ __forceinline__ void xcd_barrier_complete(unsigned* bar, unsigned x, unsigned& nloc, unsigned& nx) {
  const unsigned G = gridDim.x * gridDim.y * gridDim.z;
  unsigned sum, cnt, mine, sp = 0u;
  for (;;) {
    sum = 0u; cnt = 0u; mine = 0u;
#pragma unroll
    for (unsigned j = 0; j < 16; ++j) { const unsigned c = xb_ld(&bar[XB_XCNT(j)]); sum += c; cnt += (c > 0u) ? 1u : 0u; mine = (j == x) ? c : mine; }
    if (sum == G) break;
    __builtin_amdgcn_s_sleep(1);
    if ((++sp & 255u) == 0u) { if (xb_ld(&bar[XB_TMO])) break; if (sp > XB_SPIN_CAP) { atomicAdd(&bar[XB_TMO], 1u); break; } }
  }
  nloc = mine > 0u ? mine : 1u; nx = cnt > 0u ? cnt : 1u;
}
__device__ __forceinline__ void xcd_barrier(const XcdBarrier& b) {
  asm volatile("s_waitcnt vmcnt(0)" ::: "memory");
  __syncthreads();
  if (threadIdx.x == 0) {
    unsigned* bar = b.bar;
    __builtin_amdgcn_s_waitcnt(0);
    unsigned nloc = b.st[0], nx = b.st[1];
    if (nloc == 0u) { xcd_barrier_complete(bar, b.x, nloc, nx); b.st[0] = nloc; b.st[1] = nx; }
    const unsigned old = xb_add(&bar[XB_XSUB(b.x)], 1u);
    const unsigned gen = old / nloc;
    if (old + 1u == (gen + 1u) * nloc) {
      __builtin_amdgcn_fence(__ATOMIC_RELEASE, "agent");
      asm volatile("s_waitcnt vmcnt(0)" ::: "memory");
      const unsigned og = xb_add(&bar[XB_TOP], 1u);
      const unsigned tg = og / nx;
      if (og + 1u == (tg + 1u) * nx) xb_add(&bar[XB_TOPGEN], 1u);
      else XB_SPIN(xb_ld(&bar[XB_TOPGEN]) == tg, bar);
      __builtin_amdgcn_fence(__ATOMIC_ACQUIRE, "agent");
      xb_add(&bar[XB_XGEN(b.x)], 1u);
      asm volatile("s_waitcnt vmcnt(0)" ::: "memory");
    } else {
      XB_SPIN(xb_ld(&bar[XB_XGEN(b.x)]) == gen, bar);
      __builtin_amdgcn_fence(__ATOMIC_ACQUIRE, "agent");
      asm volatile("s_waitcnt vmcnt(0)" ::: "memory");
    }
  }
  __syncthreads();
}

constexpr int NPHASE = 23;

__device__ __forceinline__ void run_phase(CP p, int ph, char* smem, int* s_item, const int dry) {
  float* smf = (float*)smem;
  u16* smh = (u16*)smem;
  const u16* xn = (const u16*)(p->ws + OFF_XN);
  const u16* hp = (const u16*)(p->ws + OFF_HP);
  const u16* ymix = (const u16*)(p->ws + OFF_YMIX);
  if (ph == 0) { prep_phase(p, smf); return; }
  if (ph == 22) { norm_phase(p, 0, 3); return; }
  int l = (ph - 1) / 11, q = (ph - 1) % 11;
  if (l == 1 && q >= 6) q += 1;
  if (q == 0 || q == 3 || q == 8) { norm_phase(p, l, q == 0 ? 0 : (q == 3 ? 1 : 2)); return; }
  if (q == 1 || q == 9) {
    const int f = (q == 9) ? 1 : 0;
    gemm_phase<EPI_SWIGLU>(p, xn, (const u16*)(p->ws + OFF_WIN + (l * 2 + f) * SZ_WIN), 1024, 22, l, 0, 0.f, smh);
    return;
  }
  if (q == 2 || q == 7 || q == 10) {
    const u16* A = (q == 7) ? ymix : hp;
    const u16* Bt = (q == 7) ? (const u16*)(p->ws + OFF_WMO + (size_t)l * D * D * 2)
                             : (const u16*)(p->ws + OFF_WOUT + (l * 2 + (q == 10 ? 1 : 0)) * SZ_WOUT);
    const int K = (q == 7) ? 1024 : DFF;
    const int gch = (q == 2) ? 2 : (q == 7 ? 5 : 8);
    const float coef = dry ? 0.f : ((q == 7) ? 1.f : 0.5f);
    gemm_phase<EPI_RESID>(p, A, Bt, K, 4, l, gch, coef, smh);
    return;
  }
  if (q == 4) {
    if (l == 0) gemm_phase<EPI_MIX0>(p, xn, (const u16*)(p->ws + OFF_WMI0), 1024, 12, l, 0, 0.f, smh);
    else gemm_phase<EPI_MIX1>(p, xn, (const u16*)(p->ws + OFF_WMI1), 1024, 9, l, 0, 0.f, smh);
    return;
  }
  if (q == 5) { if (l == 0) mix0_phase_a(p, smf, s_item, dry * 3); else mix1_phase(p, smf, s_item, dry * 3); return; }
  if (q == 6) { mix0_phase_b(p, smf, s_item, dry * 3); return; }
}

__global__ void __launch_bounds__(512, 2) mega(Params kp, int ph0, int ph1, int dry) {
  extern __shared__ __attribute__((aligned(16))) char smem[];
  int* s_item_p = (int*)(smem + SMEM_BYTES);
  uint4* xb_words_p = (uint4*)(smem + SMEM_BYTES + 16);
  if (threadIdx.x == 0) *xb_words_p = make_uint4(0u, 0u, 0u, 0u);
  __syncthreads();
  XcdBarrier xb = xcd_barrier_post((unsigned*)(kp.ws + OFF_BAR), (volatile LAS unsigned*)xb_words_p);
  if (ph1 < 0) cg::this_grid().sync();
  for (int ph = ph0; ph < ph1; ++ph) {
    if (ph > ph0) xcd_barrier(xb);
    CP p = (CP)__builtin_amdgcn_kernarg_segment_ptr();
    asm volatile("" : "+s"(p));
    run_phase(p, ph, smem, s_item_p, dry);
  }
}

extern "C" void kernel_launch(void* const* d_in, const int* in_sizes, int n_in, void* d_out, int out_size, void* d_ws,
                              size_t ws_size, hipStream_t stream) {
  static int grid_blocks = 0;
  if (!grid_blocks) {
    int dev = 0, cus = 0, per_cu = 0;
    hipGetDevice(&dev);
    hipDeviceGetAttribute(&cus, hipDeviceAttributeMultiprocessorCount, dev);
    hipFuncSetAttribute((const void*)mega, hipFuncAttributeMaxDynamicSharedMemorySize, DYN_LDS);
    hipOccupancyMaxActiveBlocksPerMultiprocessor(&per_cu, mega, NTH, DYN_LDS);
    if (per_cu > 1) per_cu = 1;
    if (per_cu < 1) per_cu = 1;
    grid_blocks = cus * per_cu;
  }
  if (ws_size < WS_TOTAL) fprintf(stderr, "workspace too small: %zu < %zu\n", ws_size, (size_t)WS_TOTAL);
  Params p{};
  for (int i = 0; i < 37; ++i) p.in[i] = (const float*)d_in[i];
  p.out = (float*)d_out;
  p.ws = (char*)d_ws;
  hipMemsetAsync((char*)d_ws + OFF_CTR, 0, 16384, stream);
#if SINGLE_LAUNCH
  int ph0 = 0, ph1 = NPHASE, dry = 0;
  void* args[] = {&p, &ph0, &ph1, &dry};
  hipError_t e = hipLaunchCooperativeKernel((void*)mega, dim3(grid_blocks), dim3(NTH), args, DYN_LDS, stream);
  if (e != hipSuccess) fprintf(stderr, "cooperative launch failed: %s (grid %d)\n", hipGetErrorString(e), grid_blocks);
#else
  for (int ph = 0; ph < NPHASE; ++ph) {
    mega<<<grid_blocks, NTH, DYN_LDS, stream>>>(p, ph, ph + 1, 0);
    int q = (ph - 1) % 11; const int l = (ph - 1) / 11; if (l == 1 && q >= 6) q += 1;
    const bool mid = ph > 0 && ph < 22;
    const bool is_gemm1 = mid && (q == 1 || q == 9), is_gemm2 = mid && (q == 2 || q == 10), is_gmix = mid && (q == 4 || q == 7);
    const bool is_mix = mid && (q == 5 || q == 6), is_norm = mid && (q == 0 || q == 3 || q == 8);
    if (((REP_MASK & 1) && is_gemm1) || ((REP_MASK & 2) && is_gemm2) || ((REP_MASK & 4) && is_gmix) || ((REP_MASK & 8) && is_mix) ||
        ((REP_MASK & 16) && ph == 0) || ((REP_MASK & 32) && is_norm))
      mega<<<grid_blocks, NTH, DYN_LDS, stream>>>(p, ph, ph + 1, 1);
  }
#endif
}
```

Before: 1.779 ms.

## Fold RMSNorm+adaLN into GEMM epilogues and weights, removing separate norm phases

```diff
diff --git a/kernel.hip b/kernel.hip
--- a/kernel.hip
+++ b/kernel.hip
@@ -40,7 +40,10 @@
 constexpr size_t OFF_ROPE = OFF_MOD + 2 * 3 * 9216 * 4;
 constexpr size_t OFF_CTR = OFF_ROPE + 2 * 1024 * 32 * 4;
 constexpr size_t OFF_BAR = OFF_CTR + 256;
-constexpr size_t OFF_XN = OFF_BAR + 16384 - 256;
+constexpr size_t OFF_ROWSS = OFF_CTR + 16384;
+constexpr size_t OFF_BIAS = OFF_ROWSS + (size_t)7 * MTOK * 4;
+constexpr size_t ZERO_BYTES = 16384 + (size_t)7 * MTOK * 4 + (size_t)2 * 3 * 3 * NFF * 4;
+constexpr size_t OFF_XN = OFF_CTR + ZERO_BYTES;
 constexpr size_t OFF_YMIX = OFF_XN + (size_t)MTOK * D * 2;
 constexpr size_t OFF_HP = OFF_YMIX + (size_t)MTOK * D * 2;
 constexpr size_t OFF_GATES = OFF_HP + (size_t)MTOK * PSTR * 2;
@@ -97,7 +100,8 @@
 __device__ __forceinline__ float sigmoidf_(float x) { return 1.f / (1.f + expf(-x)); }
 __device__ __forceinline__ float logsigmoidf_(float x) { return fminf(x, 0.f) - log1pf(expf(-fabsf(x))); }
 
-__device__ void conv_tile(const float* __restrict__ W, int K, int N, u16* __restrict__ Wt, int perm, int kt, int nt, float* T, int t, bool valid) {
+__device__ void conv_tile(const float* __restrict__ W, int K, int N, u16* __restrict__ Wt, int perm, int kt, int nt, float* T, int t, bool valid,
+                          const float* shp, float* biasp) {
   {
     int r = t >> 4, c4 = t & 15;
     int c = c4 * 4;
@@ -117,7 +121,21 @@
       tt[0] = v.x; tt[1] = v.y; tt[2] = v.z; tt[3] = v.w;
     }
   }
-  __syncthreads();
+  if (biasp && t < 192) T[4224 + t] = shp[(t >> 6) * 9216 + kt * 64 + (t & 63)];
+  __syncthreads();
+  if (valid && biasp && t < 192) {
+    int a = t >> 6, c = t & 63;
+    int src;
+    if (perm == 1) src = ((nt & 3) < 2 ? 0 : DFF) + (nt >> 2) * 128 + (nt & 1) * 64 + c;
+    else { int bj = (nt & 3) >> 1, wc = (nt & 1) * 2 + (c >> 5), w = c & 31; src = (nt >> 2) * 256 + wc * 64 + bj * 32 + w; }
+    if (src < N) {
+      const float* sh = T + 4224 + a * 64;
+      float acc = 0.f;
+#pragma unroll 16
+      for (int k = 0; k < 64; ++k) acc += sh[k] * T[k * 65 + c];
+      unsafeAtomicAdd(biasp + a * NFF + src, acc);
+    }
+  }
   if (valid) {
     int n = t >> 2, kp = t & 3;
     unsigned o[8];
@@ -177,41 +195,31 @@
   __syncthreads();
 }
 
-__device__ __forceinline__ void prep_phase(CP p, float* sm) {
+__device__ __forceinline__ void prep_a_phase(CP p, float* sm) {
   const int tid = get_tid(), half = tid >> 8, t = tid & 255;
   float* smh = sm + half * 8192;
-  constexpr int U_CONV = 10304, U_ADA = 288, U_ROPE = 64, U_COPY = 320;
+  constexpr int U_CONV = 3328, U_ADA = 288, U_ROPE = 64;
+  for (int ub = blockIdx.x * 2; ub < U_ADA; ub += gridDim.x * 2) {
+    int u = ub + half;
+    adaln_unit(p, u, smh, t, u < U_ADA);
+  }
   for (int ub = blockIdx.x * 2; ub < U_CONV; ub += gridDim.x * 2) {
     int u = ub + half;
     bool valid = u < U_CONV;
     if (!valid) u = 0;
-    const float* W; u16* Wt; int K, N, perm, tt, ntn;
-    if (u < 5632) {
-      int mi = u / 1408; tt = u % 1408;
-      int l = mi >> 1, f = mi & 1;
-      W = p->in[(l ? I_L1 : I_L0) + (f ? L_F2I : L_F1I)];
-      Wt = (u16*)(p->ws + OFF_WIN + mi * SZ_WIN);
-      K = 1024; N = NFF; perm = 1; ntn = 88;
-    } else if (u < 8448) {
-      int v = u - 5632; int mi = v / 704; tt = v % 704;
+    const float* W; u16* Wt; int K, tt;
+    if (u < 2816) {
+      int mi = u / 704; tt = u % 704;
       int l = mi >> 1, f = mi & 1;
       W = p->in[(l ? I_L1 : I_L0) + (f ? L_F2O : L_F1O)];
       Wt = (u16*)(p->ws + OFF_WOUT + mi * SZ_WOUT);
-      K = DFF; N = 1024; perm = 0; ntn = 16;
-    } else if (u < 9216) {
-      tt = u - 8448; W = p->in[I_L0 + L_MI]; Wt = (u16*)(p->ws + OFF_WMI0); K = 1024; N = P0N; perm = 2; ntn = 48;
-    } else if (u < 9792) {
-      tt = u - 9216; W = p->in[I_L1 + L_MI]; Wt = (u16*)(p->ws + OFF_WMI1); K = 1024; N = P1N; perm = 2; ntn = 36;
+      K = DFF;
     } else {
-      int v = u - 9792; int l = v / 256; tt = v % 256;
-      W = p->in[(l ? I_L1 : I_L0) + L_MO]; Wt = (u16*)(p->ws + OFF_WMO + (size_t)l * D * D * 2); K = 1024; N = 1024; perm = 0; ntn = 16;
-    }
-    int nt = tt % ntn, kt = tt / ntn;
-    conv_tile(W, K, N, Wt, perm, kt, nt, smh, t, valid);
-  }
-  for (int ub = blockIdx.x * 2; ub < U_ADA; ub += gridDim.x * 2) {
-    int u = ub + half;
-    adaln_unit(p, u, smh, t, u < U_ADA);
+      int v = u - 2816; int l = v / 256; tt = v % 256;
+      W = p->in[(l ? I_L1 : I_L0) + L_MO]; Wt = (u16*)(p->ws + OFF_WMO + (size_t)l * D * D * 2); K = 1024;
+    }
+    int nt = tt % 16, kt = tt / 16;
+    conv_tile(W, K, 1024, Wt, 0, kt, nt, smh, t, valid, nullptr, nullptr);
   }
   for (int u = blockIdx.x; u < U_ROPE; u += gridDim.x) {
     int e = u * 512 + tid;
@@ -223,57 +231,72 @@
     rc[e] = cosf(ang);
     rc[32768 + e] = sinf(ang);
   }
-  for (int v = blockIdx.x; v < U_COPY; v += gridDim.x) {
-    float4* dst = (float4*)(p->out + O_X);
-#pragma unroll 4
-    for (int i = 0; i < 16; ++i) {
-      size_t idx = (size_t)v * 8192 + i * 512 + tid;
-      float4 val = (idx < (size_t)NCTX * 256) ? ((const float4*)p->in[I_XP])[idx] : ((const float4*)p->in[I_XS])[idx - (size_t)NCTX * 256];
-      dst[idx] = val;
-    }
-  }
-}
-
-__device__ __forceinline__ void norm_phase(CP p, int l, int which) {
+}
+
+__device__ __forceinline__ void prep_b_phase(CP p, float* sm, const int dry) {
+  const int tid = get_tid(), half = tid >> 8, t = tid & 255, lane = tid & 63, w = tid >> 6;
+  float* smh = sm + half * 8192;
+  const float* mod = (const float*)(p->ws + OFF_MOD);
+  float* bias = (float*)(p->ws + OFF_BIAS);
+  constexpr int U_CONV = 6976;
+  for (int ub = blockIdx.x * 2; ub < U_CONV; ub += gridDim.x * 2) {
+    int u = ub + half;
+    bool valid = u < U_CONV;
+    if (!valid) u = 0;
+    const float* W; u16* Wt; int N, perm, tt, ntn, l, which;
+    if (u < 5632) {
+      int mi = u / 1408; tt = u % 1408;
+      l = mi >> 1; int f = mi & 1; which = f ? 2 : 0;
+      W = p->in[(l ? I_L1 : I_L0) + (f ? L_F2I : L_F1I)];
+      Wt = (u16*)(p->ws + OFF_WIN + mi * SZ_WIN);
+      N = NFF; perm = 1; ntn = 88;
+    } else if (u < 6400) {
+      tt = u - 5632; l = 0; which = 1; W = p->in[I_L0 + L_MI]; Wt = (u16*)(p->ws + OFF_WMI0); N = P0N; perm = 2; ntn = 48;
+    } else {
+      tt = u - 6400; l = 1; which = 1; W = p->in[I_L1 + L_MI]; Wt = (u16*)(p->ws + OFF_WMI1); N = P1N; perm = 2; ntn = 36;
+    }
+    int nt = tt % ntn, kt = tt / ntn;
+    conv_tile(W, 1024, N, Wt, perm, kt, nt, smh, t, valid, mod + (l * 3) * 9216 + (3 * which) * 1024, dry ? nullptr : bias + (size_t)((l * 3 + which) * 3) * NFF);
+  }
+  {
+    float* x = p->out + O_X;
+    u16* xn = (u16*)(p->ws + OFF_XN);
+    float* rowss = (float*)(p->ws + OFF_ROWSS);
+    const float4* g = (const float4*)(p->in[I_L0 + L_NORM]);
+    for (int row = blockIdx.x * 8 + w; row < MTOK; row += gridDim.x * 8) {
+      const float4* src = (row < NCTX) ? (const float4*)(p->in[I_XP] + (size_t)row * D) : (const float4*)(p->in[I_XS] + (size_t)(row - NCTX) * D);
+      float4* xr = (float4*)(x + (size_t)row * D);
+      const float4* sc = (const float4*)(mod + (size_t)cond_of(row) * 9216 + 1024);
+      float ss = 0.f;
+#pragma unroll
+      for (int i = 0; i < 4; ++i) {
+        int q = lane + i * 64;
+        float4 v = src[q];
+        ss += v.x * v.x + v.y * v.y + v.z * v.z + v.w * v.w;
+        xr[q] = v;
+        float4 gg = g[q], s2 = sc[q];
+        uint2 o = make_uint2(pack2(v.x * (gg.x * (1.f + s2.x)), v.y * (gg.y * (1.f + s2.y))), pack2(v.z * (gg.z * (1.f + s2.z)), v.w * (gg.w * (1.f + s2.w))));
+        *(uint2*)(xn + (size_t)row * D + q * 4) = o;
+      }
+      ss = wave_sum(ss);
+      if (lane == 0) rowss[row] = ss;
+    }
+  }
+}
+
+__device__ __forceinline__ void final_phase(CP p) {
   const int tid = get_tid(), lane = tid & 63, w = tid >> 6;
   float* x = p->out + O_X;
-  const float* mod = (const float*)(p->ws + OFF_MOD);
-  u16* xn = (u16*)(p->ws + OFF_XN);
+  const float* rowss = (const float*)(p->ws + OFF_ROWSS) + 6 * MTOK;
+  const float4* g = (const float4*)p->in[I_NF];
   for (int row = blockIdx.x * 8 + w; row < MTOK; row += gridDim.x * 8) {
     float4* xr = (float4*)(x + (size_t)row * D);
-    float4 v[4];
-    float ss = 0.f;
+    const float rstd = rsqrtf(rowss[row] * (1.f / 1024.f) + EPS);
 #pragma unroll
     for (int i = 0; i < 4; ++i) {
-      v[i] = xr[lane + i * 64];
-      ss += v[i].x * v[i].x + v[i].y * v[i].y + v[i].z * v[i].z + v[i].w * v[i].w;
-    }
-    ss = wave_sum(ss);
-    float rstd = rsqrtf(ss * (1.f / 1024.f) + EPS);
-    if (which == 3) {
-      const float4* g = (const float4*)p->in[I_NF];
-#pragma unroll
-      for (int i = 0; i < 4; ++i) {
-        float4 gg = g[lane + i * 64];
-        float4 o = make_float4(v[i].x * rstd * gg.x, v[i].y * rstd * gg.y, v[i].z * rstd * gg.z, v[i].w * rstd * gg.w);
-        xr[lane + i * 64] = o;
-      }
-    } else {
-      const float4* g = (const float4*)(p->in[(l ? I_L1 : I_L0) + L_NORM] + which * 1024);
-      const float* mb = mod + (l * 3 + cond_of(row)) * 9216;
-      const float4* sh = (const float4*)(mb + (3 * which) * 1024);
-      const float4* sc = (const float4*)(mb + (3 * which + 1) * 1024);
-#pragma unroll
-      for (int i = 0; i < 4; ++i) {
-        int q = lane + i * 64;
-        float4 gg = g[q], s1 = sh[q], s2 = sc[q];
-        float a = (v[i].x * rstd * gg.x) * (1.f + s2.x) + s1.x;
-        float b = (v[i].y * rstd * gg.y) * (1.f + s2.y) + s1.y;
-        float c = (v[i].z * rstd * gg.z) * (1.f + s2.z) + s1.z;
-        float d = (v[i].w * rstd * gg.w) * (1.f + s2.w) + s1.w;
-        uint2 o = make_uint2(pack2(a, b), pack2(c, d));
-        *(uint2*)(xn + (size_t)row * D + q * 4) = o;
-      }
+      int q = lane + i * 64;
+      float4 v = xr[q], gg = g[q];
+      xr[q] = make_float4(v.x * rstd * gg.x, v.y * rstd * gg.y, v.z * rstd * gg.z, v.w * rstd * gg.w);
     }
   }
 }
@@ -292,7 +315,7 @@
 
 template <int EPI>
 __device__ __forceinline__ void gemm256_tile(CP p, const u16* A, const u16* Bt, const int K,
-                                             const int brow, const int bcol, int l, int gchunk, float coef, u16* shm, const int tid) {
+                                             const int brow, const int bcol, int l, int gchunk, float coef, int nid, u16* shm, const int tid) {
 #define SAI(b, h) ((b) * 2 + (h))
 #define SBI(b, h) (4 + (b) * 2 + (h))
 #define STAGE(PI, BASE, br, kt) do { \
@@ -378,6 +401,11 @@
   if (EPI == EPI_SWIGLU) {
     u16* H = (u16*)(p->ws + OFF_HP);
     const int hc0 = (bcol >> 1) + wc * 32 + fr;
+    const float* rowss = (const float*)(p->ws + OFF_ROWSS) + (size_t)nid * MTOK;
+    const float* bias = (const float*)(p->ws + OFF_BIAS) + (size_t)(nid * 3 + cond_of(brow)) * NFF;
+    float bg[2], bu[2];
+#pragma unroll
+    for (int n = 0; n < 2; ++n) { bg[n] = bias[hc0 + n * 16]; bu[n] = bias[DFF + hc0 + n * 16]; }
 #pragma unroll
     for (int ai = 0; ai < 2; ++ai)
 #pragma unroll
@@ -385,9 +413,10 @@
 #pragma unroll
         for (int j = 0; j < 4; ++j) {
           int row = brow + ai * 128 + wr * 64 + m * 16 + fq * 4 + j;
+          const float rstd = rsqrtf(rowss[row] * (1.f / 1024.f) + EPS);
 #pragma unroll
           for (int n = 0; n < 2; ++n) {
-            float g = acc[ai][0][m][n][j], u = acc[ai][1][m][n][j];
+            float g = acc[ai][0][m][n][j] * rstd + bg[n], u = acc[ai][1][m][n][j] * rstd + bu[n];
             float h = g / (1.f + __expf(-g)) * u;
             H[(size_t)row * DFF + hc0 + n * 16] = f2bf(h);
           }
@@ -395,6 +424,23 @@
   } else if (EPI == EPI_RESID) {
     float* x = p->out + O_X;
     const float* mod = (const float*)(p->ws + OFF_MOD);
+    u16* xn = (u16*)(p->ws + OFF_XN);
+    float* rowss = (float*)(p->ws + OFF_ROWSS) + (size_t)nid * MTOK;
+    const int cnd = cond_of(brow);
+    const float* gp = mod + (l * 3 + cnd) * 9216 + gchunk * 1024;
+    const bool has_next = nid < 6;
+    const int ln = (nid % 6) / 3, wn = nid % 3;
+    const float* ngp = p->in[(ln ? I_L1 : I_L0) + L_NORM] + wn * 1024;
+    const float* scp = mod + (ln * 3 + cnd) * 9216 + (3 * wn + 1) * 1024;
+    float gt[2][2], gs[2][2];
+#pragma unroll
+    for (int bj = 0; bj < 2; ++bj)
+#pragma unroll
+      for (int n = 0; n < 2; ++n) {
+        int col = bcol + bj * 128 + wc * 32 + n * 16 + fr;
+        gt[bj][n] = coef * gp[col];
+        gs[bj][n] = has_next ? ngp[col] * (1.f + scp[col]) : 0.f;
+      }
 #pragma unroll
     for (int ai = 0; ai < 2; ++ai)
 #pragma unroll
@@ -402,21 +448,33 @@
 #pragma unroll
         for (int j = 0; j < 4; ++j) {
           int row = brow + ai * 128 + wr * 64 + m * 16 + fq * 4 + j;
-          const float* gp = mod + (l * 3 + cond_of(row)) * 9216 + gchunk * 1024;
+          float ss = 0.f;
 #pragma unroll
           for (int bj = 0; bj < 2; ++bj)
 #pragma unroll
             for (int n = 0; n < 2; ++n) {
               int col = bcol + bj * 128 + wc * 32 + n * 16 + fr;
               size_t idx = (size_t)row * D + col;
-              x[idx] = x[idx] + coef * gp[col] * acc[ai][bj][m][n][j];
+              float xv = x[idx] + gt[bj][n] * acc[ai][bj][m][n][j];
+              x[idx] = xv;
+              ss += xv * xv;
+              if (has_next) xn[idx] = f2bf(xv * gs[bj][n]);
             }
+          ss = grp16_sum(ss);
+          if (fr == 0 && nid < 7) unsafeAtomicAdd(rowss + row, ss);
         }
   } else {
     u16* proj = (u16*)(p->ws + OFF_HP);
     const bool isctx = brow < NCTX;
     const int c0 = bcol + wc * 64;
     const float* rc = (const float*)(p->ws + OFF_ROPE);
+    const float* rowss = (const float*)(p->ws + OFF_ROWSS) + (size_t)nid * MTOK;
+    const float* bias = (const float*)(p->ws + OFF_BIAS) + (size_t)(nid * 3 + cond_of(brow)) * NFF;
+    float bz[2][2];
+#pragma unroll
+    for (int bj = 0; bj < 2; ++bj)
+#pragma unroll
+      for (int n = 0; n < 2; ++n) { int col = c0 + bj * 32 + n * 16 + fr; bz[bj][n] = (col < ((EPI == EPI_MIX0) ? P0N : P1N)) ? bias[col] : 0.f; }
     bool do_norm = false, do_rope = false;
     const float* ng = nullptr;
     float* o32 = nullptr; int ostr = 0;
@@ -444,12 +502,13 @@
 #pragma unroll
           for (int j = 0; j < 4; ++j) {
             int row = brow + ai * 128 + wr * 64 + m * 16 + fq * 4 + j;
+            const float rstd = rsqrtf(rowss[row] * (1.f / 1024.f) + EPS);
 #pragma unroll
             for (int bj = 0; bj < 2; ++bj)
 #pragma unroll
               for (int n = 0; n < 2; ++n) {
                 int col = c0 + bj * 32 + n * 16 + fr;
-                float v = acc[ai][bj][m][n][j];
+                float v = acc[ai][bj][m][n][j] * rstd + bz[bj][n];
                 if (col < 2336) gates[(size_t)row * 32 + (col - 2304)] = v + gb[col - 2304];
                 else if (col < P0N) proj[(size_t)row * PSTR + col] = f2bf(v);
               }
@@ -462,7 +521,9 @@
 #pragma unroll
           for (int j = 0; j < 4; ++j) {
             int row = brow + ai * 128 + wr * 64 + m * 16 + fq * 4 + j;
-            float v0 = acc[ai][0][m][0][j], v1 = acc[ai][0][m][1][j], v2 = acc[ai][1][m][0][j], v3 = acc[ai][1][m][1][j];
+            const float rstd0 = rsqrtf(rowss[row] * (1.f / 1024.f) + EPS);
+            float v0 = acc[ai][0][m][0][j] * rstd0 + bz[0][0], v1 = acc[ai][0][m][1][j] * rstd0 + bz[0][1];
+            float v2 = acc[ai][1][m][0][j] * rstd0 + bz[1][0], v3 = acc[ai][1][m][1][j] * rstd0 + bz[1][1];
             if (do_norm) {
               float ss = v0 * v0 + v1 * v1 + v2 * v2 + v3 * v3;
               ss = grp16_sum(ss);
@@ -489,7 +550,7 @@
 }
 
 template <int EPI>
-__device__ __forceinline__ void gemm_phase(CP p, const u16* A, const u16* Bt, int K, int nN, int l, int gchunk, float coef, u16* smem) {
+__device__ __forceinline__ void gemm_phase(CP p, const u16* A, const u16* Bt, int K, int nN, int l, int gchunk, float coef, int nid, u16* smem) {
   const int tid = get_tid();
   const int nM = MTOK / BM, nwg = nM * nN;
   for (int t = blockIdx.x; t < nwg; t += gridDim.x) {
@@ -498,7 +559,7 @@
       wgid = (xcd < r ? xcd * (q + 1) : r * (q + 1) + (xcd - r) * q) + off; }
     int nig = WGM * nN, gid = wgid / nig, fm = gid * WGM, gsz = min(nM - fm, WGM);
     int pm = fm + ((wgid % nig) % gsz), pn = (wgid % nig) / gsz;
-    gemm256_tile<EPI>(p, A, Bt, K, pm * BM, pn * BM, l, gchunk, coef, smem, tid);
+    gemm256_tile<EPI>(p, A, Bt, K, pm * BM, pn * BM, l, gchunk, coef, nid, smem, tid);
   }
 }
 
@@ -512,47 +573,75 @@
   d[2] = make_float4(bflo(b.x) * scale, bfhi(b.x) * scale, bflo(b.y) * scale, bfhi(b.y) * scale);
   d[3] = make_float4(bflo(b.z) * scale, bfhi(b.z) * scale, bflo(b.w) * scale, bfhi(b.w) * scale);
 }
+__device__ __forceinline__ void tile_ld_regs(const u16* src, long rstride, int tid, uint4& a, uint4& b) {
+  int r = tid >> 2, part = tid & 3;
+  const uint4* s = (const uint4*)(src + (long)r * rstride + part * 16);
+  a = s[0]; b = s[1];
+}
+__device__ __forceinline__ void tile_st_regs(float* dst, int tid, const uint4& a, const uint4& b, float scale) {
+  int r = tid >> 2, part = tid & 3;
+  float4* d = (float4*)(dst + r * TS + part * 16);
+  d[0] = make_float4(bflo(a.x) * scale, bfhi(a.x) * scale, bflo(a.y) * scale, bfhi(a.y) * scale);
+  d[1] = make_float4(bflo(a.z) * scale, bfhi(a.z) * scale, bflo(a.w) * scale, bfhi(a.w) * scale);
+  d[2] = make_float4(bflo(b.x) * scale, bfhi(b.x) * scale, bflo(b.y) * scale, bfhi(b.y) * scale);
+  d[3] = make_float4(bflo(b.z) * scale, bfhi(b.z) * scale, bflo(b.w) * scale, bfhi(b.w) * scale);
+}
 __device__ __forceinline__ void load_tile_f32(float* dst, const float* src, long rstride, int tid) {
   int r = tid >> 2, part = tid & 3;
   const float4* s = (const float4*)(src + (long)r * rstride + part * 16);
   float4* d = (float4*)(dst + r * TS + part * 16);
   d[0] = s[0]; d[1] = s[1]; d[2] = s[2]; d[3] = s[3];
 }
+typedef __attribute__((ext_vector_type(2))) float f32x2;
 __device__ __forceinline__ void qk_micro(const float* Qs, const float* Ks, int ty, int tx, float s[4][4]) {
+  f32x2 s2[4][4];
 #pragma unroll
   for (int i = 0; i < 4; ++i)
 #pragma unroll
-    for (int j = 0; j < 4; ++j) s[i][j] = 0.f;
+    for (int j = 0; j < 4; ++j) s2[i][j] = (f32x2){0.f, 0.f};
 #pragma unroll 2
   for (int d4 = 0; d4 < 16; ++d4) {
-    float4 q[4], k[4];
-#pragma unroll
-    for (int i = 0; i < 4; ++i) q[i] = *(const float4*)(Qs + (ty * 4 + i) * TS + d4 * 4);
-#pragma unroll
-    for (int j = 0; j < 4; ++j) k[j] = *(const float4*)(Ks + (tx + 16 * j) * TS + d4 * 4);
+    f32x4 q[4], k[4];
+#pragma unroll
+    for (int i = 0; i < 4; ++i) q[i] = *(const f32x4*)(Qs + (ty * 4 + i) * TS + d4 * 4);
+#pragma unroll
+    for (int j = 0; j < 4; ++j) k[j] = *(const f32x4*)(Ks + (tx + 16 * j) * TS + d4 * 4);
 #pragma unroll
     for (int i = 0; i < 4; ++i)
 #pragma unroll
-      for (int j = 0; j < 4; ++j)
-        s[i][j] += q[i].x * k[j].x + q[i].y * k[j].y + q[i].z * k[j].z + q[i].w * k[j].w;
-  }
+      for (int j = 0; j < 4; ++j) {
+        s2[i][j] += q[i].xy * k[j].xy;
+        s2[i][j] += q[i].zw * k[j].zw;
+      }
+  }
+#pragma unroll
+  for (int i = 0; i < 4; ++i)
+#pragma unroll
+    for (int j = 0; j < 4; ++j) s[i][j] = s2[i][j].x + s2[i][j].y;
 }
 __device__ __forceinline__ void pv_micro(const float* Ps, const float* Vs, int ty, int tx, float o[4][4]) {
+  f32x2 oa[4], ob[4];
+#pragma unroll
+  for (int i = 0; i < 4; ++i) { oa[i] = (f32x2){o[i][0], o[i][1]}; ob[i] = (f32x2){o[i][2], o[i][3]}; }
 #pragma unroll 2
   for (int s4 = 0; s4 < 16; ++s4) {
-    float4 pp[4], v[4];
-#pragma unroll
-    for (int i = 0; i < 4; ++i) pp[i] = *(const float4*)(Ps + (ty * 4 + i) * TS + s4 * 4);
-#pragma unroll
-    for (int q = 0; q < 4; ++q) v[q] = *(const float4*)(Vs + (s4 * 4 + q) * TS + tx * 4);
-#pragma unroll
-    for (int i = 0; i < 4; ++i) {
-      o[i][0] += pp[i].x * v[0].x + pp[i].y * v[1].x + pp[i].z * v[2].x + pp[i].w * v[3].x;
-      o[i][1] += pp[i].x * v[0].y + pp[i].y * v[1].y + pp[i].z * v[2].y + pp[i].w * v[3].y;
-      o[i][2] += pp[i].x * v[0].z + pp[i].y * v[1].z + pp[i].z * v[2].z + pp[i].w * v[3].z;
-      o[i][3] += pp[i].x * v[0].w + pp[i].y * v[1].w + pp[i].z * v[2].w + pp[i].w * v[3].w;
-    }
-  }
+    f32x4 pp[4], v[4];
+#pragma unroll
+    for (int i = 0; i < 4; ++i) pp[i] = *(const f32x4*)(Ps + (ty * 4 + i) * TS + s4 * 4);
+#pragma unroll
+    for (int q = 0; q < 4; ++q) v[q] = *(const f32x4*)(Vs + (s4 * 4 + q) * TS + tx * 4);
+#pragma unroll
+    for (int i = 0; i < 4; ++i)
+#pragma unroll
+      for (int q = 0; q < 4; ++q) {
+        const float ps = pp[i][q];
+        const f32x2 p2 = (f32x2){ps, ps};
+        oa[i] += p2 * v[q].xy;
+        ob[i] += p2 * v[q].zw;
+      }
+  }
+#pragma unroll
+  for (int i = 0; i < 4; ++i) { o[i][0] = oa[i].x; o[i][1] = oa[i].y; o[i][2] = ob[i].x; o[i][3] = ob[i].y; }
 }
 
 struct AttnDesc {
@@ -745,6 +834,21 @@
     if (t < 64) sn[t] = p->in[I_SN][ch * 64 + t];
     m = p->in[I_SM][ch];
   }
+  uint4 ka, kb, va, vb;
+  float g_li = 0.f, g_fp = 0.f;
+  auto prefetch = [&](int cc) {
+    const int tok0 = dir ? (L - 1 - cc * 64) : cc * 64;
+    const long rs = dir ? -(long)PSTR : (long)PSTR;
+    const u16* base = proj + (size_t)(seq0 + tok0) * PSTR;
+    tile_ld_regs(base + 1280 + head * 64, rs, t, ka, kb);
+    tile_ld_regs(base + 1792 + head * 64, rs, t, va, vb);
+    if (t < 64) {
+      int tr = seq0 + (dir ? tok0 - lane : tok0 + lane);
+      g_li = gates[(size_t)tr * 32 + (dir * 2) * 8 + head];
+      g_fp = gates[(size_t)tr * 32 + (dir * 2 + 1) * 8 + head];
+    }
+  };
+  prefetch(0);
   for (int cc = 0; cc < nc; ++cc) {
     __syncthreads();
     const int slot = st_slot(isctx, b, dir, head, cc);
@@ -753,15 +857,10 @@
       *(float4*)(stC + (size_t)slot * 4096 + (ty * 4 + i) * 64 + tx * 4) = make_float4(c[i][0], c[i][1], c[i][2], c[i][3]);
     if (t < 64) stn[slot * 64 + t] = sn[t];
     if (t == 0) stm[slot] = m;
-    const int tok0 = dir ? (L - 1 - cc * 64) : cc * 64;
-    const long rs = dir ? -(long)PSTR : (long)PSTR;
-    const u16* base = proj + (size_t)(seq0 + tok0) * PSTR;
-    load_tile_bf16(Ks, base + 1280 + head * 64, rs, 0.125f, t);
-    load_tile_bf16(Vs, base + 1792 + head * 64, rs, 1.f, t);
+    tile_st_regs(Ks, t, ka, kb, 0.125f);
+    tile_st_regs(Vs, t, va, vb, 1.f);
     if (t < 64) {
-      int tr = seq0 + (dir ? tok0 - lane : tok0 + lane);
-      float li = gates[(size_t)tr * 32 + (dir * 2) * 8 + head];
-      float fp = gates[(size_t)tr * 32 + (dir * 2 + 1) * 8 + head];
+      float li = g_li, fp = g_fp;
       float lf = logsigmoidf_(fp);
       float bb = wave_scan_add(lf, lane);
       float a = li - bb;
@@ -771,6 +870,7 @@
       sws[lane] = expf(blast + a - mnew);
       if (lane == 0) { ssc[0] = expf(blast + m - mnew); ssc[1] = mnew; }
     }
+    if (cc + 1 < nc) prefetch(cc + 1);
     __syncthreads();
     const float wc = ssc[0];
     m = ssc[1];
@@ -779,17 +879,26 @@
 #pragma unroll
       for (int j = 0; j < 4; ++j) c[i][j] *= wc;
     float nacc = 0.f;
+    {
+      f32x2 ca[4], cb[4];
+#pragma unroll
+      for (int i = 0; i < 4; ++i) { ca[i] = (f32x2){c[i][0], c[i][1]}; cb[i] = (f32x2){c[i][2], c[i][3]}; }
 #pragma unroll 4
-    for (int s = 0; s < 64; ++s) {
-      float w = sws[s];
-      float4 kk = *(const float4*)(Ks + s * TS + ty * 4);
-      float4 vv = *(const float4*)(Vs + s * TS + tx * 4);
-      float k0 = kk.x * w, k1 = kk.y * w, k2 = kk.z * w, k3 = kk.w * w;
-      c[0][0] += k0 * vv.x; c[0][1] += k0 * vv.y; c[0][2] += k0 * vv.z; c[0][3] += k0 * vv.w;
-      c[1][0] += k1 * vv.x; c[1][1] += k1 * vv.y; c[1][2] += k1 * vv.z; c[1][3] += k1 * vv.w;
-      c[2][0] += k2 * vv.x; c[2][1] += k2 * vv.y; c[2][2] += k2 * vv.z; c[2][3] += k2 * vv.w;
-      c[3][0] += k3 * vv.x; c[3][1] += k3 * vv.y; c[3][2] += k3 * vv.z; c[3][3] += k3 * vv.w;
-      if (t < 64) nacc += w * Ks[s * TS + t];
+      for (int s = 0; s < 64; ++s) {
+        const float w = sws[s];
+        const f32x4 kk = *(const f32x4*)(Ks + s * TS + ty * 4);
+        const f32x4 vv = *(const f32x4*)(Vs + s * TS + tx * 4);
+#pragma unroll
+        for (int i = 0; i < 4; ++i) {
+          const float kw = kk[i] * w;
+          const f32x2 k2 = (f32x2){kw, kw};
+          ca[i] += k2 * vv.xy;
+          cb[i] += k2 * vv.zw;
+        }
+        if (t < 64) nacc += w * Ks[s * TS + t];
+      }
+#pragma unroll
+      for (int i = 0; i < 4; ++i) { c[i][0] = ca[i].x; c[i][1] = ca[i].y; c[i][2] = cb[i].x; c[i][3] = cb[i].y; }
     }
     if (t < 64) sn[t] = wc * sn[t] + nacc;
   }
@@ -1073,41 +1182,42 @@
   __syncthreads();
 }
 
-constexpr int NPHASE = 23;
-
+constexpr int NPHASE = 18;
 __device__ __forceinline__ void run_phase(CP p, int ph, char* smem, int* s_item, const int dry) {
   float* smf = (float*)smem;
   u16* smh = (u16*)smem;
   const u16* xn = (const u16*)(p->ws + OFF_XN);
   const u16* hp = (const u16*)(p->ws + OFF_HP);
   const u16* ymix = (const u16*)(p->ws + OFF_YMIX);
-  if (ph == 0) { prep_phase(p, smf); return; }
-  if (ph == 22) { norm_phase(p, 0, 3); return; }
-  int l = (ph - 1) / 11, q = (ph - 1) % 11;
-  if (l == 1 && q >= 6) q += 1;
-  if (q == 0 || q == 3 || q == 8) { norm_phase(p, l, q == 0 ? 0 : (q == 3 ? 1 : 2)); return; }
-  if (q == 1 || q == 9) {
-    const int f = (q == 9) ? 1 : 0;
-    gemm_phase<EPI_SWIGLU>(p, xn, (const u16*)(p->ws + OFF_WIN + (l * 2 + f) * SZ_WIN), 1024, 22, l, 0, 0.f, smh);
+  if (ph == 0) { prep_a_phase(p, smf); return; }
+  if (ph == 1) { prep_b_phase(p, smf, dry); return; }
+  if (ph == 17) { final_phase(p); return; }
+  const int l = (ph >= 10) ? 1 : 0;
+  int q = ph - (l ? 10 : 2);
+  if (l == 1 && q >= 4) q += 1;
+  if (q == 0 || q == 6) {
+    const int f = (q == 6) ? 1 : 0;
+    gemm_phase<EPI_SWIGLU>(p, xn, (const u16*)(p->ws + OFF_WIN + (l * 2 + f) * SZ_WIN), 1024, 22, l, 0, 0.f, l * 3 + (f ? 2 : 0), smh);
     return;
   }
-  if (q == 2 || q == 7 || q == 10) {
-    const u16* A = (q == 7) ? ymix : hp;
-    const u16* Bt = (q == 7) ? (const u16*)(p->ws + OFF_WMO + (size_t)l * D * D * 2)
-                             : (const u16*)(p->ws + OFF_WOUT + (l * 2 + (q == 10 ? 1 : 0)) * SZ_WOUT);
-    const int K = (q == 7) ? 1024 : DFF;
-    const int gch = (q == 2) ? 2 : (q == 7 ? 5 : 8);
-    const float coef = dry ? 0.f : ((q == 7) ? 1.f : 0.5f);
-    gemm_phase<EPI_RESID>(p, A, Bt, K, 4, l, gch, coef, smh);
+  if (q == 1 || q == 5 || q == 7) {
+    const u16* A = (q == 5) ? ymix : hp;
+    const u16* Bt = (q == 5) ? (const u16*)(p->ws + OFF_WMO + (size_t)l * D * D * 2)
+                             : (const u16*)(p->ws + OFF_WOUT + (l * 2 + (q == 7 ? 1 : 0)) * SZ_WOUT);
+    const int K = (q == 5) ? 1024 : DFF;
+    const int gch = (q == 1) ? 2 : (q == 5 ? 5 : 8);
+    const float coef = dry ? 0.f : ((q == 5) ? 1.f : 0.5f);
+    const int nid_next = l * 3 + ((q == 1) ? 1 : (q == 5 ? 2 : 3));
+    gemm_phase<EPI_RESID>(p, A, Bt, K, 4, l, gch, coef, dry ? 7 : nid_next, smh);
     return;
   }
-  if (q == 4) {
-    if (l == 0) gemm_phase<EPI_MIX0>(p, xn, (const u16*)(p->ws + OFF_WMI0), 1024, 12, l, 0, 0.f, smh);
-    else gemm_phase<EPI_MIX1>(p, xn, (const u16*)(p->ws + OFF_WMI1), 1024, 9, l, 0, 0.f, smh);
+  if (q == 2) {
+    if (l == 0) gemm_phase<EPI_MIX0>(p, xn, (const u16*)(p->ws + OFF_WMI0), 1024, 12, l, 0, 0.f, 1, smh);
+    else gemm_phase<EPI_MIX1>(p, xn, (const u16*)(p->ws + OFF_WMI1), 1024, 9, l, 0, 0.f, 4, smh);
     return;
   }
-  if (q == 5) { if (l == 0) mix0_phase_a(p, smf, s_item, dry * 3); else mix1_phase(p, smf, s_item, dry * 3); return; }
-  if (q == 6) { mix0_phase_b(p, smf, s_item, dry * 3); return; }
+  if (q == 3) { if (l == 0) mix0_phase_a(p, smf, s_item, dry * 3); else mix1_phase(p, smf, s_item, dry * 3); return; }
+  if (q == 4) { mix0_phase_b(p, smf, s_item, dry * 3); return; }
 }
 
 __global__ void __launch_bounds__(512, 2) mega(Params kp, int ph0, int ph1, int dry) {
@@ -1144,7 +1254,7 @@
   for (int i = 0; i < 37; ++i) p.in[i] = (const float*)d_in[i];
   p.out = (float*)d_out;
   p.ws = (char*)d_ws;
-  hipMemsetAsync((char*)d_ws + OFF_CTR, 0, 16384, stream);
+  hipMemsetAsync((char*)d_ws + OFF_CTR, 0, ZERO_BYTES, stream);
 #if SINGLE_LAUNCH
   int ph0 = 0, ph1 = NPHASE, dry = 0;
   void* args[] = {&p, &ph0, &ph1, &dry};
@@ -1153,12 +1263,10 @@
 #else
   for (int ph = 0; ph < NPHASE; ++ph) {
     mega<<<grid_blocks, NTH, DYN_LDS, stream>>>(p, ph, ph + 1, 0);
-    int q = (ph - 1) % 11; const int l = (ph - 1) / 11; if (l == 1 && q >= 6) q += 1;
-    const bool mid = ph > 0 && ph < 22;
-    const bool is_gemm1 = mid && (q == 1 || q == 9), is_gemm2 = mid && (q == 2 || q == 10), is_gmix = mid && (q == 4 || q == 7);
-    const bool is_mix = mid && (q == 5 || q == 6), is_norm = mid && (q == 0 || q == 3 || q == 8);
-    if (((REP_MASK & 1) && is_gemm1) || ((REP_MASK & 2) && is_gemm2) || ((REP_MASK & 4) && is_gmix) || ((REP_MASK & 8) && is_mix) ||
-        ((REP_MASK & 16) && ph == 0) || ((REP_MASK & 32) && is_norm))
+    const bool g1 = (ph == 2 || ph == 8 || ph == 10 || ph == 15), g2 = (ph == 3 || ph == 9 || ph == 11 || ph == 16);
+    const bool mi = (ph == 4 || ph == 12), mo = (ph == 7 || ph == 14), mx = (ph == 5 || ph == 6 || ph == 13);
+    if (((REP_MASK & 1) && g1) || ((REP_MASK & 2) && g2) || ((REP_MASK & 4) && (mi || mo)) || ((REP_MASK & 8) && mx) ||
+        ((REP_MASK & 16) && ph == 0) || ((REP_MASK & 32) && ph == 1))
       mega<<<grid_blocks, NTH, DYN_LDS, stream>>>(p, ph, ph + 1, 1);
   }
 #endif
```

After: 1.768 ms. About the same (-0.6%).
